# Kernel optimization log

Measured on AMD Instinct MI355X. Metric: run time of the kernel, lower is better.

The kernel has to match this reference:

```python
"""Hybrid streaming encoder trunk: one inference step for two request groups sharing weights.

Each of DEPTH layers (post-norm, DeepNorm residual scaling):
  z = x @ w_in  (one combined input projection, columns split among head groups)
  A: chunked gMLP spatial gating (4 heads x 64 ch, 128-position chunks, lower-triangular W_s)
  B: multi-head latent attention (8 heads, latent 256, decoupled rotary key 32), block-causal CHUNK mask
  C: RG-LRU (4 block-diagonal gate blocks x 64 ch) after width-4 causal depthwise conv, gated by gelu branch
  x = LN(ALPHA * x + concat(A, B, C) @ w_o)
  x = LN(ALPHA * x + ConvFFN(x))   (up-proj -> causal depthwise conv width 3 -> gelu gate * value -> down)

Inputs:
  x_prompt        (BATCH, SEQ, D_MODEL)        first chunks, positions 0..SEQ-1
  x_sample        (DEC_BATCH, DEC_SEQ, D_MODEL) later chunk, positions PAST_LEN..PAST_LEN+DEC_SEQ-1
  cache_kv_latent (DEPTH, DEC_BATCH, PAST_LEN, KV_LORA)   normalised MLA latent rows
  cache_k_rope    (DEPTH, DEC_BATCH, PAST_LEN, ROPE_DIM)  rotated decoupled keys
  state_lru_h     (DEPTH, DEC_BATCH, D_C)                 RG-LRU hidden state
  state_lru_conv  (DEPTH, DEC_BATCH, LRU_CONV-1, D_C)     last conv input rows of RG-LRU branch
  state_ffn_conv  (DEPTH, DEC_BATCH, FFN_CONV-1, 2*D_FF)  last up-projected rows of ConvFFN
  followed by the per-layer weights (leading DEPTH axis).

Output tuple:
  y_prompt        (BATCH, SEQ, D_MODEL)
  y_sample        (DEC_BATCH, DEC_SEQ, D_MODEL)
  p_kv_latent     (DEPTH, BATCH, SEQ, KV_LORA)
  p_k_rope        (DEPTH, BATCH, SEQ, ROPE_DIM)
  p_lru_h         (DEPTH, BATCH, D_C)
  p_lru_conv      (DEPTH, BATCH, LRU_CONV-1, D_C)
  p_ffn_conv      (DEPTH, BATCH, FFN_CONV-1, 2*D_FF)
  s_kv_latent     (DEPTH, DEC_BATCH, DEC_SEQ, KV_LORA)
  s_k_rope        (DEPTH, DEC_BATCH, DEC_SEQ, ROPE_DIM)
  s_gmlp_v        (DEPTH, DEC_BATCH, DEC_SEQ, D_A)   v rows opening the new 128-position gMLP chunk
  s_lru_h         (DEPTH, DEC_BATCH, D_C)
  s_lru_conv      (DEPTH, DEC_BATCH, LRU_CONV-1, D_C)
  s_ffn_conv      (DEPTH, DEC_BATCH, FFN_CONV-1, 2*D_FF)
"""
import jax, jax.numpy as jnp
from jax import lax

D_MODEL = 1024
BATCH = 16
SEQ = 2048
DEPTH = 4
DEC_BATCH = 32
DEC_SEQ = 32
PAST_LEN = 4096

CHUNK = 64
Q_BLOCK = 128
GMLP_CHUNK = 128
D_A = D_MODEL // 4
N_A_HEADS = 4
A_HEAD = D_A // N_A_HEADS
D_B = D_MODEL // 2
N_B_HEADS = 8
V_DIM = D_B // N_B_HEADS
NOPE_DIM = 64
ROPE_DIM = 32
Q_LORA = 384
KV_LORA = 256
ROPE_THETA = 10000.0
ATTN_SCALE = (NOPE_DIM + ROPE_DIM) ** -0.5
D_C = D_MODEL // 4
N_C_BLOCKS = 4
C_HEAD = D_C // N_C_BLOCKS
LRU_CONV = 4
LRU_C = 8.0
D_MIX = D_A + D_B + D_C
IN_SPLITS = (D_A, D_A, Q_LORA, KV_LORA, ROPE_DIM, D_C, D_C)
D_IN = sum(IN_SPLITS)
D_FF = 2816
FFN_CONV = 3
ALPHA = (2.0 * DEPTH) ** 0.25
BETA = (8.0 * DEPTH) ** -0.25
LN_EPS = 1e-5
RMS_EPS = 1e-6


def _split_points(sizes):
    pts, acc = [], 0
    for s in sizes[:-1]:
        acc += s
        pts.append(acc)
    return pts


def layer_norm(x, g, b):
    xf = x.astype(jnp.float32)
    mu = jnp.mean(xf, axis=-1, keepdims=True)
    var = jnp.mean(jnp.square(xf - mu), axis=-1, keepdims=True)
    return ((xf - mu) * lax.rsqrt(var + LN_EPS) * g + b).astype(x.dtype)


def rms_norm(x, g):
    xf = x.astype(jnp.float32)
    ms = jnp.mean(jnp.square(xf), axis=-1, keepdims=True)
    return (xf * lax.rsqrt(ms + RMS_EPS) * g).astype(x.dtype)


def apply_rope(x, pos):
    r = x.shape[-1]
    inv = 1.0 / (ROPE_THETA ** (jnp.arange(0, r, 2, dtype=jnp.float32) / r))
    ang = pos.astype(jnp.float32)[:, None] * inv[None, :]
    cos = jnp.cos(ang)[None, :, None, :]
    sin = jnp.sin(ang)[None, :, None, :]
    xf = x.astype(jnp.float32)
    x1, x2 = xf[..., : r // 2], xf[..., r // 2:]
    return jnp.concatenate([x1 * cos - x2 * sin, x1 * sin + x2 * cos], axis=-1).astype(x.dtype)


def causal_dwconv(x, prev, w, b):
    k = w.shape[0]
    t = x.shape[1]
    xp = jnp.concatenate([prev.astype(x.dtype), x], axis=1)
    y = b + xp[:, 0:t] * w[0]
    for j in range(1, k):
        y = y + xp[:, j:j + t] * w[j]
    return y, xp[:, t:]


def gmlp_spatial_gate(u, v, w_s, b_s):
    bsz, t, _ = v.shape
    ln = min(t, GMLP_CHUNK)
    n = t // ln
    w = jnp.tril(w_s[:, :ln, :ln])
    vb = v.reshape(bsz, n, ln, N_A_HEADS, A_HEAD)
    s = jnp.einsum('hij,bnjhd->bnihd', w, vb) + b_s[:, :ln].T[None, None, :, :, None]
    return u * s.reshape(bsz, t, D_A)


def mla_prompt_attention(q_nope, q_rope, k_nope, k_rope, v):
    bsz, t, h, _ = q_nope.shape
    nb = t // Q_BLOCK
    kchunk = jnp.arange(t) // CHUNK
    neg = jnp.finfo(jnp.float32).min

    def block(args):
        qn, qr, qc = args
        s = (jnp.einsum('bqhd,bkhd->bhqk', qn, k_nope)
             + jnp.einsum('bqhr,bkr->bhqk', qr, k_rope)).astype(jnp.float32) * ATTN_SCALE
        s = jnp.where(kchunk[None, :] <= qc[:, None], s, neg)
        p = jax.nn.softmax(s, axis=-1).astype(v.dtype)
        return jnp.einsum('bhqk,bkhd->bqhd', p, v)

    qn_b = q_nope.reshape(bsz, nb, Q_BLOCK, h, NOPE_DIM).swapaxes(0, 1)
    qr_b = q_rope.reshape(bsz, nb, Q_BLOCK, h, ROPE_DIM).swapaxes(0, 1)
    qc_b = (jnp.arange(t) // CHUNK).reshape(nb, Q_BLOCK)
    out = lax.map(block, (qn_b, qr_b, qc_b))
    return out.swapaxes(0, 1).reshape(bsz, t, h, V_DIM)


def mla_sample_attention(q_nope, q_rope, c_all, kr_all, w_uk, w_uv):
    q_lat = jnp.einsum('bqhd,chd->bqhc', q_nope, w_uk)
    s = (jnp.einsum('bqhc,bkc->bhqk', q_lat, c_all)
         + jnp.einsum('bqhr,bkr->bhqk', q_rope, kr_all)).astype(jnp.float32) * ATTN_SCALE
    p = jax.nn.softmax(s, axis=-1).astype(c_all.dtype)
    o_lat = jnp.einsum('bhqk,bkc->bqhc', p, c_all)
    return jnp.einsum('bqhc,chd->bqhd', o_lat, w_uv)


def linear_recurrence(a, b, h0):
    def combine(left, right):
        a1, b1 = left
        a2, b2 = right
        return a1 * a2, a2 * b1 + b2
    a_cum, b_cum = lax.associative_scan(combine, (a, b), axis=1)
    h = a_cum * h0[:, None, :] + b_cum
    return h, h[:, -1]


def trunk_layer(x, pos, lp, lat_cache, kr_cache, lru_conv_prev, lru_h0, ffn_conv_prev):
    bsz, t, _ = x.shape
    z = x @ lp['w_in']
    u, v, cq, ckv, kr, xc_in, gate_c = jnp.split(z, _split_points(IN_SPLITS), axis=-1)

    u = jax.nn.gelu(u)
    v = jax.nn.gelu(v)
    a_out = gmlp_spatial_gate(u, v, lp['gmlp_w_s'], lp['gmlp_b_s'])

    cq_n = rms_norm(cq, lp['mla_q_norm_g'])
    q = (cq_n @ lp['mla_w_uq']).reshape(bsz, t, N_B_HEADS, NOPE_DIM + ROPE_DIM)
    q_nope = q[..., :NOPE_DIM]
    q_rope = apply_rope(q[..., NOPE_DIM:], pos)
    ckv_n = rms_norm(ckv, lp['mla_kv_norm_g'])
    kr_rot = apply_rope(kr[:, :, None, :], pos)[:, :, 0, :]
    if lat_cache is None:
        k_nope = jnp.einsum('btc,chd->bthd', ckv_n, lp['mla_w_uk'])
        v_b = jnp.einsum('btc,chd->bthd', ckv_n, lp['mla_w_uv'])
        b_out = mla_prompt_attention(q_nope, q_rope, k_nope, kr_rot, v_b)
    else:
        c_all = jnp.concatenate([lat_cache.astype(ckv_n.dtype), ckv_n], axis=1)
        kr_all = jnp.concatenate([kr_cache.astype(kr_rot.dtype), kr_rot], axis=1)
        b_out = mla_sample_attention(q_nope, q_rope, c_all, kr_all, lp['mla_w_uk'], lp['mla_w_uv'])

    xc, lru_conv_new = causal_dwconv(xc_in, lru_conv_prev, lp['lru_conv_w'], lp['lru_conv_b'])
    xb = xc.reshape(bsz, t, N_C_BLOCKS, C_HEAD)
    r = jax.nn.sigmoid(jnp.einsum('btnd,nde->btne', xb, lp['lru_w_r']).reshape(bsz, t, D_C) + lp['lru_b_r'])
    ig = jax.nn.sigmoid(jnp.einsum('btnd,nde->btne', xb, lp['lru_w_i']).reshape(bsz, t, D_C) + lp['lru_b_i'])
    log_a = -LRU_C * r.astype(jnp.float32) * jax.nn.softplus(-lp['lru_lam'].astype(jnp.float32))
    a = jnp.exp(log_a)
    b_in = jnp.sqrt(-jnp.expm1(2.0 * log_a)) * (ig * xc).astype(jnp.float32)
    h, h_last = linear_recurrence(a, b_in, lru_h0.astype(jnp.float32))
    c_out = h.astype(x.dtype) * jax.nn.gelu(gate_c)

    mix = jnp.concatenate([a_out, b_out.reshape(bsz, t, D_B), c_out], axis=-1) @ lp['w_o']
    x = layer_norm(ALPHA * x + mix, lp['ln1_g'], lp['ln1_b'])

    up = x @ lp['ffn_w_up']
    upc, ffn_conv_new = causal_dwconv(up, ffn_conv_prev, lp['ffn_conv_w'], lp['ffn_conv_b'])
    g_ff, val = upc[..., :D_FF], upc[..., D_FF:]
    f = (jax.nn.gelu(g_ff) * val) @ lp['ffn_w_down']
    x = layer_norm(ALPHA * x + f, lp['ln2_g'], lp['ln2_b'])
    return x, v, ckv_n, kr_rot, lru_conv_new, h_last.astype(x.dtype), ffn_conv_new


def setup_inputs(seed: int = 0) -> dict:
    key = jax.random.key(seed)
    ks = iter(jax.random.split(key, 40))
    f32 = jnp.float32

    def nrm(shape, scale):
        return jax.random.normal(next(ks), shape, f32) * scale

    u = jax.random.uniform(next(ks), (DEPTH, D_C), f32, minval=0.9, maxval=0.999)
    a_base = u ** (1.0 / LRU_C)
    lam = jnp.log(a_base) - jnp.log1p(-a_base)
    return {
        'x_prompt': nrm((BATCH, SEQ, D_MODEL), 1.0),
        'x_sample': nrm((DEC_BATCH, DEC_SEQ, D_MODEL), 1.0),
        'cache_kv_latent': nrm((DEPTH, DEC_BATCH, PAST_LEN, KV_LORA), 1.0),
        'cache_k_rope': nrm((DEPTH, DEC_BATCH, PAST_LEN, ROPE_DIM), 1.0),
        'state_lru_h': nrm((DEPTH, DEC_BATCH, D_C), 0.5),
        'state_lru_conv': nrm((DEPTH, DEC_BATCH, LRU_CONV - 1, D_C), 1.0),
        'state_ffn_conv': nrm((DEPTH, DEC_BATCH, FFN_CONV - 1, 2 * D_FF), 1.0),
        'ln1_g': 1.0 + nrm((DEPTH, D_MODEL), 0.02),
        'ln1_b': nrm((DEPTH, D_MODEL), 0.02),
        'ln2_g': 1.0 + nrm((DEPTH, D_MODEL), 0.02),
        'ln2_b': nrm((DEPTH, D_MODEL), 0.02),
        'w_in': nrm((DEPTH, D_MODEL, D_IN), D_MODEL ** -0.5),
        'w_o': nrm((DEPTH, D_MIX, D_MODEL), BETA * D_MIX ** -0.5),
        'gmlp_w_s': nrm((DEPTH, N_A_HEADS, GMLP_CHUNK, GMLP_CHUNK), GMLP_CHUNK ** -0.5),
        'gmlp_b_s': 1.0 + nrm((DEPTH, N_A_HEADS, GMLP_CHUNK), 0.02),
        'mla_q_norm_g': 1.0 + nrm((DEPTH, Q_LORA), 0.02),
        'mla_w_uq': nrm((DEPTH, Q_LORA, N_B_HEADS * (NOPE_DIM + ROPE_DIM)), Q_LORA ** -0.5),
        'mla_kv_norm_g': 1.0 + nrm((DEPTH, KV_LORA), 0.02),
        'mla_w_uk': nrm((DEPTH, KV_LORA, N_B_HEADS, NOPE_DIM), KV_LORA ** -0.5),
        'mla_w_uv': nrm((DEPTH, KV_LORA, N_B_HEADS, V_DIM), KV_LORA ** -0.5),
        'lru_conv_w': nrm((DEPTH, LRU_CONV, D_C), LRU_CONV ** -0.5),
        'lru_conv_b': nrm((DEPTH, D_C), 0.01),
        'lru_w_r': nrm((DEPTH, N_C_BLOCKS, C_HEAD, C_HEAD), C_HEAD ** -0.5),
        'lru_b_r': nrm((DEPTH, D_C), 0.01),
        'lru_w_i': nrm((DEPTH, N_C_BLOCKS, C_HEAD, C_HEAD), C_HEAD ** -0.5),
        'lru_b_i': nrm((DEPTH, D_C), 0.01),
        'lru_lam': lam,
        'ffn_w_up': nrm((DEPTH, D_MODEL, 2 * D_FF), D_MODEL ** -0.5),
        'ffn_conv_w': nrm((DEPTH, FFN_CONV, 2 * D_FF), FFN_CONV ** -0.5),
        'ffn_conv_b': nrm((DEPTH, 2 * D_FF), 0.01),
        'ffn_w_down': nrm((DEPTH, D_FF, D_MODEL), BETA * D_FF ** -0.5),
    }


def reference(x_prompt, x_sample, cache_kv_latent, cache_k_rope, state_lru_h, state_lru_conv,
              state_ffn_conv, ln1_g, ln1_b, ln2_g, ln2_b, w_in, w_o, gmlp_w_s, gmlp_b_s,
              mla_q_norm_g, mla_w_uq, mla_kv_norm_g, mla_w_uk, mla_w_uv, lru_conv_w, lru_conv_b,
              lru_w_r, lru_b_r, lru_w_i, lru_b_i, lru_lam, ffn_w_up, ffn_conv_w, ffn_conv_b,
              ffn_w_down):
    bp, s_len, _ = x_prompt.shape
    t_len = x_sample.shape[1]
    past = cache_kv_latent.shape[2]
    pos_p = jnp.arange(s_len)
    pos_d = past + jnp.arange(t_len)
    zeros_lru_conv = jnp.zeros((bp, LRU_CONV - 1, D_C), x_prompt.dtype)
    zeros_lru_h = jnp.zeros((bp, D_C), x_prompt.dtype)
    zeros_ffn_conv = jnp.zeros((bp, FFN_CONV - 1, 2 * D_FF), x_prompt.dtype)

    xp, xd = x_prompt, x_sample
    p_lat, p_kr, p_h, p_lconv, p_fconv = [], [], [], [], []
    s_lat, s_kr, s_v, s_h, s_lconv, s_fconv = [], [], [], [], [], []
    for l in range(DEPTH):
        lp = {
            'w_in': w_in[l], 'w_o': w_o[l], 'ln1_g': ln1_g[l], 'ln1_b': ln1_b[l],
            'ln2_g': ln2_g[l], 'ln2_b': ln2_b[l], 'gmlp_w_s': gmlp_w_s[l], 'gmlp_b_s': gmlp_b_s[l],
            'mla_q_norm_g': mla_q_norm_g[l], 'mla_w_uq': mla_w_uq[l],
            'mla_kv_norm_g': mla_kv_norm_g[l], 'mla_w_uk': mla_w_uk[l], 'mla_w_uv': mla_w_uv[l],
            'lru_conv_w': lru_conv_w[l], 'lru_conv_b': lru_conv_b[l], 'lru_w_r': lru_w_r[l],
            'lru_b_r': lru_b_r[l], 'lru_w_i': lru_w_i[l], 'lru_b_i': lru_b_i[l], 'lru_lam': lru_lam[l],
            'ffn_w_up': ffn_w_up[l], 'ffn_conv_w': ffn_conv_w[l], 'ffn_conv_b': ffn_conv_b[l],
            'ffn_w_down': ffn_w_down[l],
        }
        xp, _, lat_p, kr_p, lconv_p, h_p, fconv_p = trunk_layer(
            xp, pos_p, lp, None, None, zeros_lru_conv, zeros_lru_h, zeros_ffn_conv)
        xd, v_d, lat_d, kr_d, lconv_d, h_d, fconv_d = trunk_layer(
            xd, pos_d, lp, cache_kv_latent[l], cache_k_rope[l], state_lru_conv[l],
            state_lru_h[l], state_ffn_conv[l])
        p_lat.append(lat_p); p_kr.append(kr_p); p_h.append(h_p)
        p_lconv.append(lconv_p); p_fconv.append(fconv_p)
        s_lat.append(lat_d); s_kr.append(kr_d); s_v.append(v_d); s_h.append(h_d)
        s_lconv.append(lconv_d); s_fconv.append(fconv_d)

    return (xp, xd,
            jnp.stack(p_lat), jnp.stack(p_kr), jnp.stack(p_h), jnp.stack(p_lconv), jnp.stack(p_fconv),
            jnp.stack(s_lat), jnp.stack(s_kr), jnp.stack(s_v), jnp.stack(s_h), jnp.stack(s_lconv),
            jnp.stack(s_fconv))
```

## Files before the change

### kernel.hip

```cpp
#include <hip/hip_runtime.h>
#include <hip/hip_cooperative_groups.h>
#include <cstdio>
#include <cstdint>
namespace cg = cooperative_groups;

typedef _Float16 h16;
typedef _Float16 h8 __attribute__((ext_vector_type(8)));
typedef _Float16 h4 __attribute__((ext_vector_type(4)));
typedef _Float16 h2 __attribute__((ext_vector_type(2)));
typedef float f4 __attribute__((ext_vector_type(4)));
typedef short s4v __attribute__((__vector_size__(8)));
#define LAS __attribute__((address_space(3)))
#define DEVI __device__ __forceinline__

constexpr int DM = 1024, NB = 16, SEQ = 2048, DEPTH = 4, DBATCH = 32, DSEQ = 32, PAST = 4096;
constexpr int MP = NB * SEQ, MS = DBATCH * DSEQ, MT = MP + MS;
constexpr int DIN = 1696, ZW = 1792, DFF = 2816, DFF2 = 5632;
constexpr int QW = 768, KW = 768, VW = 512, QLW = 2304, CSW = 2560, KNW = 288;
constexpr float ALPHA = 1.681792830507429f;
constexpr float QSCALE = 0.14724444f;
constexpr int NPOS = SEQ + DSEQ;

constexpr size_t O_Y = 0;
constexpr size_t O_PLAT = (size_t)MT * DM;
constexpr size_t O_PKR = O_PLAT + (size_t)DEPTH * MP * 256;
constexpr size_t O_PH = O_PKR + (size_t)DEPTH * MP * 32;
constexpr size_t O_PLC = O_PH + (size_t)DEPTH * NB * 256;
constexpr size_t O_PFC = O_PLC + (size_t)DEPTH * NB * 3 * 256;
constexpr size_t O_SLAT = O_PFC + (size_t)DEPTH * NB * 2 * DFF2;
constexpr size_t O_SKR = O_SLAT + (size_t)DEPTH * MS * 256;
constexpr size_t O_SV = O_SKR + (size_t)DEPTH * MS * 32;
constexpr size_t O_SH = O_SV + (size_t)DEPTH * MS * 256;
constexpr size_t O_SLC = O_SH + (size_t)DEPTH * DBATCH * 256;
constexpr size_t O_SFC = O_SLC + (size_t)DEPTH * DBATCH * 3 * 256;
constexpr size_t O_END = O_SFC + (size_t)DEPTH * DBATCH * 2 * DFF2;

constexpr size_t al(size_t x) { return (x + 255) & ~(size_t)255; }
constexpr size_t W_CTR = 0;
constexpr size_t W_PARAMS = 2048;
constexpr size_t W_BAR = 4096;
constexpr size_t W_CD = 4096 + 16384;
constexpr size_t SZ_CD = (size_t)(2 * ZW + 2 * DFF2) * 4;
constexpr size_t W_STATS = W_CD + DEPTH * SZ_CD;
constexpr size_t SZ_STATS = (size_t)MT * 2 * 4;
constexpr size_t W_ZERO_END = W_STATS + (size_t)DEPTH * 2 * SZ_STATS;
constexpr size_t W_ROPE = al(W_ZERO_END);
constexpr size_t W_SP = al(W_ROPE + (size_t)NPOS * 16 * 2 * 4);
constexpr size_t W_WIN = al(W_SP + (size_t)DEPTH * 256 * 4);
constexpr size_t SZ_WIN = (size_t)ZW * 1024 * 2;
constexpr size_t W_WUQ = W_WIN + DEPTH * SZ_WIN;   constexpr size_t SZ_WUQ = (size_t)768 * 384 * 2;
constexpr size_t W_WQL = W_WUQ + DEPTH * SZ_WUQ;   constexpr size_t SZ_WQL = (size_t)2048 * 384 * 2;
constexpr size_t W_WKV = W_WQL + DEPTH * SZ_WQL;   constexpr size_t SZ_WKV = (size_t)1024 * 256 * 2;
constexpr size_t W_WG = W_WKV + DEPTH * SZ_WKV;    constexpr size_t SZ_WG = (size_t)512 * 256 * 2;
constexpr size_t W_WO = W_WG + DEPTH * SZ_WG;      constexpr size_t SZ_WO = (size_t)1024 * 1024 * 2;
constexpr size_t W_WOS = W_WO + DEPTH * SZ_WO;     constexpr size_t SZ_WOS = (size_t)8 * 64 * 256 * 2;
constexpr size_t W_WUP = W_WOS + DEPTH * SZ_WOS;   constexpr size_t SZ_WUP = (size_t)DFF2 * 1024 * 2;
constexpr size_t W_WDN = W_WUP + DEPTH * SZ_WUP;   constexpr size_t SZ_WDN = (size_t)1024 * DFF * 2;
constexpr size_t W_XH = W_WDN + DEPTH * SZ_WDN;
constexpr size_t W_Z = W_XH + (size_t)MT * 1024 * 2;
constexpr size_t W_CQN = W_Z + (size_t)MT * ZW * 2;
constexpr size_t W_CKVN = W_CQN + (size_t)MT * 384 * 2;
constexpr size_t W_XC = W_CKVN + (size_t)MP * 256 * 2;
constexpr size_t W_Q = W_XC + (size_t)MT * 256 * 2;
constexpr size_t W_K = W_Q + (size_t)MP * QW * 2;
constexpr size_t W_V = W_K + (size_t)MP * KW * 2;
constexpr size_t W_A = W_V + (size_t)MP * VW * 2;
constexpr size_t W_B = W_A + (size_t)MT * 256 * 4;
constexpr size_t W_CAT = W_B + (size_t)MT * 256 * 4;
constexpr size_t W_CATS = W_CAT + (size_t)MP * 1024 * 2;
constexpr size_t W_QLAT = W_CATS + (size_t)MS * 1024 * 2;
constexpr size_t W_KNEW = W_QLAT + (size_t)MS * QLW * 2;
constexpr size_t W_PRE = al(W_KNEW + (size_t)MS * KNW * 2);
constexpr size_t W_X1F = W_PRE + (size_t)MT * 1024 * 4;
constexpr size_t W_UP = W_X1F + (size_t)MT * 1024 * 4;
constexpr size_t W_ACT = W_UP + (size_t)MT * DFF2 * 2;
constexpr size_t W_PART = W_ACT + (size_t)MT * DFF * 2;
constexpr size_t SZ_PARTW = 16 * 1024 + 512;
constexpr size_t W_END = W_PART + (size_t)256 * 8 * SZ_PARTW;

struct Params { const float* in[31]; float* out; unsigned char* ws; };

DEVI float gelu_f(float x) { const float u = -2.302208198f * (x + 0.044715f * x * x * x); return x * __builtin_amdgcn_rcpf(1.f + __builtin_amdgcn_exp2f(u)); }
DEVI float sigmoid_f(float x) { return __builtin_amdgcn_rcpf(1.f + __builtin_amdgcn_exp2f(-1.4426950408889634f * x)); }
DEVI h8 pack8(f4 a, f4 b) { h8 r; r[0] = (h16)a[0]; r[1] = (h16)a[1]; r[2] = (h16)a[2]; r[3] = (h16)a[3]; r[4] = (h16)b[0]; r[5] = (h16)b[1]; r[6] = (h16)b[2]; r[7] = (h16)b[3]; return r; }
DEVI h4 pack4(f4 a) { h4 r; r[0] = (h16)a[0]; r[1] = (h16)a[1]; r[2] = (h16)a[2]; r[3] = (h16)a[3]; return r; }
DEVI float shx(float v, int o, int lane) { return __builtin_bit_cast(float, __builtin_amdgcn_ds_bpermute((lane ^ o) << 2, __builtin_bit_cast(int, v))); }
DEVI float wave_sum(float v, int lane) {
#pragma unroll
    for (int o = 1; o < 64; o <<= 1) v += shx(v, o, lane);
    return v;
}
DEVI int opaque_lane() { unsigned ones = ~0u; asm volatile("" : "+s"(ones)); return (int)__builtin_amdgcn_mbcnt_hi(ones, __builtin_amdgcn_mbcnt_lo(ones, 0u)); }
DEVI h4 trrd(LAS unsigned char* p) { s4v r = __builtin_amdgcn_ds_read_tr16_b64_v4i16((LAS s4v*)p); return __builtin_bit_cast(h4, r); }
DEVI h8 cat44(h4 a, h4 b) { return __builtin_shufflevector(a, b, 0, 1, 2, 3, 4, 5, 6, 7); }

constexpr int BM = 256, BK = 64, HALF = 128, HTB = HALF * BK * 2, STAGE_BYTES = 8 * HTB, NXCD = 8, WGM = 8;
DEVI int lds_byte(int r, int c) { const int st = (r >> 4) * 2 + (c >> 5), rr = r & 15, cc = c & 31, ob = rr * 64 + cc * 2; return st * 1024 + (ob ^ (((ob >> 9) & 1) << 5)); }
DEVI void stage_rc(int b, int& R, int& C) { const int st = b / 1024, sb = b % 1024, swz = sb ^ (((sb >> 9) & 1) << 5); R = (st >> 1) * 16 + swz / 64; C = (st & 1) * 32 + (swz % 64) / 2; }
DEVI int perm32(int rho) { const int n = rho >> 4, i = rho & 15; return 8 * (i >> 2) + 4 * n + (i & 3); }
struct Unit { int pm, pn; };
struct Gemm { const h16* A; const h16* Bt; int M, N, K, lda, ldb; };
struct StaticOrder {
    int nM, nN, nwg, G, c;
    DEVI void init(int M, int N, int G_, int c_) { nM = M / BM; nN = N / BM; nwg = nM * nN; G = G_; c = c_; }
    DEVI bool next(int i, Unit& u) const {
        if (c < 0) return false;
        const long L = (long)i * G + c; if (L >= nwg) return false;
        int wgid = (int)L; { const int q = nwg / NXCD, r = nwg % NXCD, xcd = wgid % NXCD, off = wgid / NXCD; wgid = (xcd < r ? xcd * (q + 1) : r * (q + 1) + (xcd - r) * q) + off; }
        const int nig = WGM * nN, gid = wgid / nig, fm = gid * WGM, gsz = (nM - fm) < WGM ? (nM - fm) : WGM;
        u.pm = fm + ((wgid % nig) % gsz); u.pn = (wgid % nig) / gsz; return true;
    }
};
template <class Epi>
DEVI void gemm_phase(LAS unsigned char* lds, const Gemm g, const StaticOrder& S, const Epi& E, const int tid) {
    const int wid = __builtin_amdgcn_readfirstlane(tid >> 6), lane = tid & 63, wr = wid >> 2, wc = wid & 3, fr = lane & 15, fq = lane >> 4;
    const int K = g.K, nt = K / BK;
    unsigned voffA[2], voffB[2];
#pragma unroll
    for (int i = 0; i < 2; ++i) { int R, C; stage_rc(tid * 16 + i * 8192, R, C); const int Rb = Epi::PERM ? ((R & ~31) + perm32(R & 31)) : R;
        voffA[i] = (unsigned)(R * g.lda + C) * 2u; voffB[i] = (unsigned)(Rb * g.ldb + C) * 2u; }
    const size_t kstep = (size_t)(BK * 2);
    const size_t hstepA = (size_t)HALF * g.lda * 2, hstepB = (size_t)HALF * g.ldb * 2;
    const size_t tstepA = 2 * hstepA, tstepB = 2 * hstepB;
    const unsigned ldsw = (unsigned)wid * 1024u;
    const int aoff = lds_byte(wr * 64 + fr, fq * 8), boff = lds_byte(wc * 32 + fr, fq * 8);
#define PG8_SA(b, h) (((b) * 2 + (h)) * HTB)
#define PG8_SB(b, h) ((4 + (b) * 2 + (h)) * HTB)
#define PG8_STAGE(bufoff, gbase, voff) do { _Pragma("unroll") for (int _i = 0; _i < 2; ++_i) \
        __builtin_amdgcn_global_load_lds((const unsigned*)((const char*)(gbase) + (voff)[_i]), (LAS unsigned*)(lds + (bufoff) + ldsw + _i * 8192), 16, 0, 0); } while (0)
#define PG8_LDA(dst, b, h) do { _Pragma("unroll") for (int m = 0; m < 4; ++m) _Pragma("unroll") for (int k = 0; k < 2; ++k) dst[m][k] = *(const LAS h8*)(lds + PG8_SA(b, h) + aoff + m * 2048 + k * 1024); } while (0)
#define PG8_LDB(dst, b, h) do { _Pragma("unroll") for (int n = 0; n < 2; ++n) _Pragma("unroll") for (int k = 0; k < 2; ++k) dst[n][k] = *(const LAS h8*)(lds + PG8_SB(b, h) + boff + n * 2048 + k * 1024); } while (0)
#define PG8_MMA(ai, bj, At, Bt) do { __builtin_amdgcn_s_setprio(1); _Pragma("unroll") for (int m = 0; m < 4; ++m) _Pragma("unroll") for (int n = 0; n < 2; ++n) _Pragma("unroll") for (int k = 0; k < 2; ++k) \
        acc[ai][bj][m][n] = __builtin_amdgcn_mfma_f32_16x16x32_f16(Bt[n][k], At[m][k], acc[ai][bj][m][n], 0, 0, 0); __builtin_amdgcn_s_setprio(0); } while (0)
#define PG8_WAIT_V(n) asm volatile("s_waitcnt vmcnt(" #n ")" ::: "memory")
#define PG8_WAIT_L(n) asm volatile("s_waitcnt lgkmcnt(" #n ")" ::: "memory")
#define PG8_BAR __builtin_amdgcn_s_barrier()
#define PG8_SCHED __builtin_amdgcn_sched_barrier(0)
    Unit cur, nxt; int ui = 0;
    if (!S.next(0, cur)) return;
    f4 acc[2][2][4][2];
#pragma unroll
    for (int a = 0; a < 2; ++a)
#pragma unroll
        for (int b = 0; b < 2; ++b)
#pragma unroll
            for (int m = 0; m < 4; ++m)
#pragma unroll
                for (int n = 0; n < 2; ++n) acc[a][b][m][n] = (f4){0.f, 0.f, 0.f, 0.f};
    h8 At[4][2], B0[2][2], B1[2][2];
    const char* cA = (const char*)g.A + (size_t)cur.pm * tstepA; const char* cB = (const char*)g.Bt + (size_t)cur.pn * tstepB;
    PG8_STAGE(PG8_SB(0, 0), cB, voffB); PG8_STAGE(PG8_SA(0, 0), cA, voffA); PG8_STAGE(PG8_SB(0, 1), cB + hstepB, voffB); PG8_STAGE(PG8_SA(0, 1), cA + hstepA, voffA);
    if (wr == 1) PG8_BAR;
    PG8_WAIT_V(4); PG8_BAR;
    PG8_STAGE(PG8_SB(1, 0), cB + kstep, voffB); PG8_STAGE(PG8_SA(1, 0), cA + kstep, voffA); PG8_STAGE(PG8_SB(1, 1), cB + hstepB + kstep, voffB);
    PG8_WAIT_V(6); PG8_BAR;
    for (;;) {
        const bool has_next = S.next(ui + 1, nxt);
        const char* nA = has_next ? (const char*)g.A + (size_t)nxt.pm * tstepA : cA; const char* nB = has_next ? (const char*)g.Bt + (size_t)nxt.pn * tstepB : cB;
        for (int t = 0; t < nt; t += 2) {
            const bool last = (t == nt - 2);
            const char* a1 = cA + (size_t)(t + 1) * kstep;
            const char* a2 = last ? nA : cA + (size_t)(t + 2) * kstep; const char* b2 = last ? nB : cB + (size_t)(t + 2) * kstep;
            const char* a3 = a2 + kstep; const char* b3 = b2 + kstep;
            PG8_LDB(B0, 0, 0); PG8_SCHED; PG8_LDA(At, 0, 0); PG8_STAGE(PG8_SA(1, 1), a1 + hstepA, voffA);
            PG8_WAIT_L(8); PG8_BAR; PG8_WAIT_L(0); PG8_MMA(0, 0, At, B0); PG8_BAR; PG8_SCHED;
            PG8_LDB(B1, 0, 1); PG8_STAGE(PG8_SB(0, 0), b2, voffB);
            PG8_BAR; PG8_WAIT_L(0); PG8_MMA(0, 1, At, B1); PG8_BAR;
            PG8_LDA(At, 0, 1); PG8_STAGE(PG8_SA(0, 0), a2, voffA);
            PG8_BAR; PG8_WAIT_L(0); PG8_MMA(1, 0, At, B0); PG8_BAR; PG8_SCHED;
            PG8_STAGE(PG8_SB(0, 1), b2 + hstepB, voffB);
            PG8_WAIT_V(6); PG8_BAR; PG8_MMA(1, 1, At, B1); PG8_BAR;
            PG8_LDB(B0, 1, 0); PG8_SCHED; PG8_LDA(At, 1, 0); PG8_STAGE(PG8_SA(0, 1), a2 + hstepA, voffA);
            PG8_WAIT_L(8); PG8_BAR; PG8_WAIT_L(0); PG8_MMA(0, 0, At, B0); PG8_BAR; PG8_SCHED;
            PG8_LDB(B1, 1, 1); PG8_STAGE(PG8_SB(1, 0), b3, voffB);
            PG8_BAR; PG8_WAIT_L(0); PG8_MMA(0, 1, At, B1); PG8_BAR;
            PG8_LDA(At, 1, 1); PG8_STAGE(PG8_SA(1, 0), a3, voffA);
            PG8_BAR; PG8_WAIT_L(0); PG8_MMA(1, 0, At, B0); PG8_BAR; PG8_SCHED;
            PG8_STAGE(PG8_SB(1, 1), b3 + hstepB, voffB);
            PG8_WAIT_V(6); PG8_BAR; PG8_MMA(1, 1, At, B1); PG8_BAR;
        }
        { int t2 = tid; asm volatile("" : "+v"(t2)); const int l2 = t2 & 63; E(acc, cur, wr, wc, l2 & 15, l2 >> 4); }
        if (!has_next) break;
#pragma unroll
        for (int a = 0; a < 2; ++a)
#pragma unroll
            for (int b = 0; b < 2; ++b)
#pragma unroll
                for (int m = 0; m < 4; ++m)
#pragma unroll
                    for (int n = 0; n < 2; ++n) acc[a][b][m][n] = (f4){0.f, 0.f, 0.f, 0.f};
        cur = nxt; cA = nA; cB = nB; ++ui;
    }
    PG8_WAIT_V(0);
    if (wr == 0) PG8_BAR;
    PG8_BAR;
#undef PG8_SA
#undef PG8_SB
#undef PG8_STAGE
#undef PG8_LDA
#undef PG8_LDB
#undef PG8_MMA
#undef PG8_WAIT_V
#undef PG8_WAIT_L
#undef PG8_BAR
#undef PG8_SCHED
}

typedef f4 Acc[2][2][4][2];
#define EPI_ROWS for (int ai = 0; ai < 2; ++ai) _Pragma("unroll") for (int m = 0; m < 4; ++m)

#define ROW_OF(r) (rowb + ((r) >> 2) * HALF + ((r) & 3) * 16)
struct EpiZ {
    static constexpr bool PERM = true;
    h16* z; float* sv; const float* st; const float* cv; const float* dv; bool fold;
    DEVI void operator()(const Acc& acc, const Unit& u, int wr, int wc, int fr, int fq) const {
        const int rowb = u.pm * BM + wr * 64 + fr, colb = u.pn * BM + wc * 32 + fq * 8;
        float mean[8], rstd[8]; f4 c[2][2], d[2][2];
#pragma unroll
        for (int r = 0; r < 8; ++r) { mean[r] = 0.f; rstd[r] = 1.f; }
#pragma unroll
        for (int bj = 0; bj < 2; ++bj)
#pragma unroll
            for (int n = 0; n < 2; ++n) { c[bj][n] = (f4){0.f, 0.f, 0.f, 0.f}; d[bj][n] = c[bj][n]; }
        if (fold) {
#pragma unroll
            for (int r = 0; r < 8; ++r) { const int row = ROW_OF(r); const float sm = st[2 * row], sq = st[2 * row + 1]; mean[r] = sm * (1.f / DM); rstd[r] = rsqrtf(sq * (1.f / DM) - mean[r] * mean[r] + 1e-5f); }
#pragma unroll
            for (int bj = 0; bj < 2; ++bj)
#pragma unroll
                for (int n = 0; n < 2; ++n) { c[bj][n] = *(const f4*)(cv + colb + bj * HALF + 4 * n); d[bj][n] = *(const f4*)(dv + colb + bj * HALF + 4 * n); } }
#pragma unroll
        for (int bj = 0; bj < 2; ++bj) { const int col = colb + bj * HALF; const bool act = col < 512 || (col >= 1440 && col < 1696);
#pragma unroll
            for (int r = 0; r < 8; ++r) { const int row = ROW_OF(r);
                f4 v0 = (acc[r >> 2][bj][r & 3][0] - c[bj][0] * mean[r]) * rstd[r] + d[bj][0], v1 = (acc[r >> 2][bj][r & 3][1] - c[bj][1] * mean[r]) * rstd[r] + d[bj][1];
                if (act) {
#pragma unroll
                    for (int e = 0; e < 4; ++e) { v0[e] = gelu_f(v0[e]); v1[e] = gelu_f(v1[e]); } }
                *(h8*)(z + (size_t)row * ZW + col) = pack8(v0, v1);
                if (row >= MP && col >= 256 && col < 512) { float* o = sv + (size_t)(row - MP) * 256 + (col - 256); *(f4*)o = v0; *(f4*)(o + 4) = v1; } } }
    }
};
struct EpiQ {
    static constexpr bool PERM = true;
    h16* q; h16* qlat; const float* ropec; const float* ropes;
    DEVI void operator()(const Acc& acc, const Unit& u, int wr, int wc, int fr, int fq) const {
        const bool samp = u.pm * BM >= MP;
        if (u.pn < 2) { if (samp) return;
#pragma unroll
            EPI_ROWS { const int row = u.pm * BM + ai * HALF + wr * 64 + m * 16 + fr;
#pragma unroll
                for (int bj = 0; bj < 2; ++bj) { const int col = u.pn * BM + bj * HALF + wc * 32 + fq * 8;
                    *(h8*)(q + (size_t)row * QW + (col >> 6) * 96 + (col & 63)) = pack8(acc[ai][bj][m][0] * QSCALE, acc[ai][bj][m][1] * QSCALE); } }
        } else {
            const int j = wc * 32 + fq * 8, head = j >> 4, i0 = j & 15; const int rowb = u.pm * BM + wr * 64 + fr;
#pragma unroll
            for (int r = 0; r < 8; ++r) { const int row = ROW_OF(r); const int pidx = samp ? SEQ + ((row - MP) & 31) : (row & (SEQ - 1));
                const size_t po = samp ? (W_QLAT - W_Q) / 2 + (size_t)(row - MP) * QLW + head * 288 + 256 + i0 : (size_t)row * QW + head * 96 + 64 + i0;
#pragma unroll
                for (int n = 0; n < 2; ++n) { const f4 cc = *(const f4*)(ropec + pidx * 16 + i0 + 4 * n), ss = *(const f4*)(ropes + pidx * 16 + i0 + 4 * n);
                    const f4 a0 = acc[r >> 2][0][r & 3][n], b0 = acc[r >> 2][1][r & 3][n];
                    *(h4*)(q + po + 4 * n) = pack4((a0 * cc - b0 * ss) * QSCALE); *(h4*)(q + po + 16 + 4 * n) = pack4((a0 * ss + b0 * cc) * QSCALE); } }
        }
    }
};
struct EpiKV {
    static constexpr bool PERM = true;
    h16* k; h16* v;
    DEVI void operator()(const Acc& acc, const Unit& u, int wr, int wc, int fr, int fq) const {
#pragma unroll
        EPI_ROWS { const int row = u.pm * BM + ai * HALF + wr * 64 + m * 16 + fr;
#pragma unroll
            for (int bj = 0; bj < 2; ++bj) { const int col = u.pn * BM + bj * HALF + wc * 32 + fq * 8; const h8 o = pack8(acc[ai][bj][m][0], acc[ai][bj][m][1]);
                if (u.pn < 2) *(h8*)(k + (size_t)row * KW + (col >> 6) * 96 + (col & 63)) = o; else *(h8*)(v + (size_t)row * VW + (col - 512)) = o; } }
    }
};
DEVI float one_minus_exp(float x) {
    const float pser = -x * (1.f + x * (0.5f + x * (0.16666667f + x * (0.041666668f + x * (0.0083333338f + x * 0.0013888889f)))));
    return x > -0.25f ? pser : 1.f - __builtin_amdgcn_exp2f(1.4426950408889634f * x);
}
struct EpiGate {
    static constexpr bool PERM = false;
    const h16* xc; float* a; float* b; const float* br; const float* bi; const float* sp;
    DEVI void operator()(const Acc& acc, const Unit& u, int wr, int wc, int fr, int fq) const {
        const int rowb = u.pm * BM + wr * 64 + fr, chb = u.pn * 128 + wc * 32 + fq * 4;
        f4 vbr[2], vbi[2], vsp[2]; h4 xv[2][8];
#pragma unroll
        for (int n = 0; n < 2; ++n) { const int ch = chb + n * 16; vbr[n] = *(const f4*)(br + ch); vbi[n] = *(const f4*)(bi + ch); vsp[n] = *(const f4*)(sp + ch) * -8.f;
#pragma unroll
            for (int r = 0; r < 8; ++r) xv[n][r] = *(const h4*)(xc + (size_t)ROW_OF(r) * 256 + ch); }
#pragma unroll
        for (int n = 0; n < 2; ++n) { const int ch = chb + n * 16;
#pragma unroll
            for (int r = 0; r < 8; ++r) { const int row = ROW_OF(r); f4 oa, ob;
#pragma unroll
                for (int e = 0; e < 4; ++e) { const float rg = sigmoid_f(acc[r >> 2][0][r & 3][n][e] + vbr[n][e]), ig = sigmoid_f(acc[r >> 2][1][r & 3][n][e] + vbi[n][e]);
                    const float la = rg * vsp[n][e]; oa[e] = __builtin_amdgcn_exp2f(1.4426950408889634f * la); ob[e] = __builtin_amdgcn_sqrtf(one_minus_exp(2.f * la)) * (ig * (float)xv[n][r][e]); }
                *(f4*)(a + (size_t)row * 256 + ch) = oa; *(f4*)(b + (size_t)row * 256 + ch) = ob; } }
    }
};
struct EpiQlat {
    static constexpr bool PERM = true;
    h16* qlat;
    DEVI void operator()(const Acc& acc, const Unit& u, int wr, int wc, int fr, int fq) const {
#pragma unroll
        EPI_ROWS { const int row = u.pm * BM + ai * HALF + wr * 64 + m * 16 + fr;
#pragma unroll
            for (int bj = 0; bj < 2; ++bj) { const int c = bj * HALF + wc * 32 + fq * 8;
                *(h8*)(qlat + (size_t)row * QLW + u.pn * 288 + c) = pack8(acc[ai][bj][m][0] * QSCALE, acc[ai][bj][m][1] * QSCALE); } }
    }
};
struct EpiRes {
    static constexpr bool PERM = true;
    h16* xh; const float* pst; const float* g; const float* b; bool ln; float* ost;
    DEVI void operator()(const Acc& acc, const Unit& u, int wr, int wc, int fr, int fq) const {
        const int rowb = u.pm * BM + wr * 64 + fr, colb = u.pn * BM + wc * 32 + fq * 8, lane = fq * 16 + fr;
        f4 gv[4], bv[4]; float mean[8], rstd[8];
#pragma unroll
        for (int k = 0; k < 4; ++k) { const int col = colb + (k >> 1) * HALF + (k & 1) * 4; gv[k] = ln ? *(const f4*)(g + col) : (f4){1.f, 1.f, 1.f, 1.f}; bv[k] = ln ? *(const f4*)(b + col) : (f4){0.f, 0.f, 0.f, 0.f}; }
#pragma unroll
        for (int r = 0; r < 8; ++r) { mean[r] = 0.f; rstd[r] = 1.f;
            if (ln) { const int row = ROW_OF(r); const float sm = pst[2 * row], sq = pst[2 * row + 1]; mean[r] = sm * (1.f / DM); rstd[r] = rsqrtf(sq * (1.f / DM) - mean[r] * mean[r] + 1e-5f); } }
        h8 cur[2], nxt[2];
#pragma unroll
        for (int bj = 0; bj < 2; ++bj) cur[bj] = *(const h8*)(xh + (size_t)ROW_OF(0) * DM + colb + bj * HALF);
#pragma unroll
        for (int r = 0; r < 8; ++r) { const int row = ROW_OF(r);
            if (r < 7) {
#pragma unroll
                for (int bj = 0; bj < 2; ++bj) nxt[bj] = *(const h8*)(xh + (size_t)ROW_OF(r + 1) * DM + colb + bj * HALF); }
            float s1 = 0.f, s2 = 0.f;
#pragma unroll
            for (int bj = 0; bj < 2; ++bj) { f4 y[2];
#pragma unroll
                for (int n = 0; n < 2; ++n) { const int k = bj * 2 + n;
                    const f4 xv = (f4){(float)cur[bj][4 * n], (float)cur[bj][4 * n + 1], (float)cur[bj][4 * n + 2], (float)cur[bj][4 * n + 3]};
                    y[n] = ((xv - mean[r]) * rstd[r] * gv[k] + bv[k]) * ALPHA + acc[r >> 2][bj][r & 3][n];
                    s1 += (y[n][0] + y[n][1]) + (y[n][2] + y[n][3]); s2 += (y[n][0] * y[n][0] + y[n][1] * y[n][1]) + (y[n][2] * y[n][2] + y[n][3] * y[n][3]); }
                *(h8*)(xh + (size_t)row * DM + colb + bj * HALF) = pack8(y[0], y[1]); }
            s1 += shx(s1, 16, lane); s2 += shx(s2, 16, lane); s1 += shx(s1, 32, lane); s2 += shx(s2, 32, lane);
            if (fq == 0) { atomicAdd(ost + 2 * row, s1); atomicAdd(ost + 2 * row + 1, s2); }
#pragma unroll
            for (int bj = 0; bj < 2; ++bj) cur[bj] = nxt[bj]; }
    }
};
struct EpiUp {
    static constexpr bool PERM = true;
    h16* up; float* pfc; size_t sdelta; const float* st; const float* cv; const float* dv; int rowoff;
    DEVI void operator()(const Acc& acc, const Unit& u, int wr, int wc, int fr, int fq) const {
        const int rowb = rowoff + u.pm * BM + wr * 64 + fr, colb = u.pn * BM + wc * 32 + fq * 8;
        float mean[8], rstd[8]; f4 c[2][2], d[2][2];
#pragma unroll
        for (int r = 0; r < 8; ++r) { const int row = ROW_OF(r); const float sm = st[2 * row], sq = st[2 * row + 1]; mean[r] = sm * (1.f / DM); rstd[r] = rsqrtf(sq * (1.f / DM) - mean[r] * mean[r] + 1e-5f); }
#pragma unroll
        for (int bj = 0; bj < 2; ++bj)
#pragma unroll
            for (int n = 0; n < 2; ++n) { c[bj][n] = *(const f4*)(cv + colb + bj * HALF + 4 * n); d[bj][n] = *(const f4*)(dv + colb + bj * HALF + 4 * n); }
#pragma unroll
        for (int r = 0; r < 8; ++r) { const int row = ROW_OF(r);
            bool has_st; size_t so;
            if (row < MP) { const int t = row & (SEQ - 1); has_st = t >= SEQ - 2; so = ((size_t)(row >> 11) * 2 + (t - (SEQ - 2))) * DFF2; }
            else { const int rs = row - MP, t = rs & 31; has_st = t >= DSEQ - 2; so = sdelta + ((size_t)(rs >> 5) * 2 + (t - (DSEQ - 2))) * DFF2; }
#pragma unroll
            for (int bj = 0; bj < 2; ++bj) { const int col = colb + bj * HALF;
                const f4 v0 = (acc[r >> 2][bj][r & 3][0] - c[bj][0] * mean[r]) * rstd[r] + d[bj][0], v1 = (acc[r >> 2][bj][r & 3][1] - c[bj][1] * mean[r]) * rstd[r] + d[bj][1];
                *(h8*)(up + (size_t)row * DFF2 + col) = pack8(v0, v1);
                if (has_st) { float* sp = pfc + so + col; *(f4*)sp = v0; *(f4*)(sp + 4) = v1; } } }
    }
};

template <int MODE>
DEVI void transpose_item(const float* W, int ldw, int nblk, h16* WT, int ldd, LAS float* scr, int item, int lane, const float* gs = nullptr, const float* bs = nullptr, float* csum = nullptr, float* dsum = nullptr) {
    const int kb = item / nblk, nb = item % nblk, k0 = 64 * kb, n0 = 32 * nb;
    int nsrc = n0 + (lane & 31);
    if (MODE == 1) { const int n = nsrc; if (n < 512) nsrc = (n >> 6) * 96 + (n & 63); else if (n < 640) nsrc = ((n - 512) >> 4) * 96 + 64 + ((n - 512) & 15); else nsrc = ((n - 640) >> 4) * 96 + 80 + ((n - 640) & 15); }
    float cs = 0.f, ds = 0.f;
#pragma unroll 8
    for (int i = 0; i < 32; ++i) { const int kk = 2 * i + (lane >> 5); float w = W[(size_t)(k0 + kk) * ldw + nsrc]; if (gs) { ds += bs[k0 + kk] * w; w *= gs[k0 + kk]; cs += w; } scr[kk * 33 + (lane & 31)] = w; }
    if (gs && csum) { atomicAdd(csum + nsrc, cs); atomicAdd(dsum + nsrc, ds); }
    __builtin_amdgcn_fence(__ATOMIC_RELEASE, "wavefront"); asm volatile("s_waitcnt lgkmcnt(0)" ::: "memory");
    const int c = lane & 7;
#pragma unroll
    for (int j = 0; j < 4; ++j) { const int n = (lane >> 3) + 8 * j; const LAS float* s = scr + (8 * c) * 33 + n;
        h8 o; o[0] = (h16)s[0 * 33]; o[1] = (h16)s[1 * 33]; o[2] = (h16)s[2 * 33]; o[3] = (h16)s[3 * 33]; o[4] = (h16)s[4 * 33]; o[5] = (h16)s[5 * 33]; o[6] = (h16)s[6 * 33]; o[7] = (h16)s[7 * 33];
        *(h8*)(WT + (size_t)(n0 + n) * ldd + k0 + 8 * c) = o; }
    asm volatile("s_waitcnt lgkmcnt(0)" ::: "memory");
}

template <int NKS, int NCT, int NQS, int KSTR>
DEVI void attn_qk(LAS unsigned char* kbase, const h8 (&qf)[NQS][NKS], f4 (&o)[NQS][NCT], float (&mrow)[NQS], float (&lrow)[NQS], h8 (&pf)[NQS][2], const int nkt, const int lane) {
    const int fr = lane & 15, g = lane >> 4;
    f4 s[NQS][4];
#pragma unroll
    for (int qs = 0; qs < NQS; ++qs)
#pragma unroll
        for (int kt = 0; kt < 4; ++kt) s[qs][kt] = (f4){-1e30f, -1e30f, -1e30f, -1e30f};
#pragma unroll
    for (int kt = 0; kt < 4; ++kt) if (kt < nkt) {
#pragma unroll
        for (int qs = 0; qs < NQS; ++qs) s[qs][kt] = (f4){0.f, 0.f, 0.f, 0.f};
#pragma unroll
        for (int ks = 0; ks < NKS; ++ks) { const h8 kf = *(const LAS h8*)(kbase + (kt * 16 + fr) * KSTR + ks * 64 + g * 16);
#pragma unroll
            for (int qs = 0; qs < NQS; ++qs) s[qs][kt] = __builtin_amdgcn_mfma_f32_16x16x32_f16(kf, qf[qs][ks], s[qs][kt], 0, 0, 0); } }
    __builtin_amdgcn_sched_barrier(0);
#pragma unroll
    for (int qs = 0; qs < NQS; ++qs) {
        float mx = -1e30f;
#pragma unroll
        for (int kt = 0; kt < 4; ++kt)
#pragma unroll
            for (int e = 0; e < 4; ++e) mx = fmaxf(mx, s[qs][kt][e]);
        mx = fmaxf(mx, shx(mx, 16, lane)); mx = fmaxf(mx, shx(mx, 32, lane));
        const float mnew = fmaxf(mrow[qs], mx), alpha = __builtin_amdgcn_exp2f(mrow[qs] - mnew); mrow[qs] = mnew;
        float ps = 0.f;
#pragma unroll
        for (int kt = 0; kt < 4; ++kt)
#pragma unroll
            for (int e = 0; e < 4; ++e) { const float p = __builtin_amdgcn_exp2f(s[qs][kt][e] - mnew); s[qs][kt][e] = p; ps += p; }
        lrow[qs] = lrow[qs] * alpha + ps;
#pragma unroll
        for (int ct = 0; ct < NCT; ++ct) o[qs][ct] *= alpha;
#pragma unroll
        for (int k2 = 0; k2 < 2; ++k2) pf[qs][k2] = pack8(s[qs][2 * k2], s[qs][2 * k2 + 1]);
    }
    __builtin_amdgcn_sched_barrier(0);
}
template <int NCT, int NQS, int VSTR>
DEVI void attn_pv(LAS unsigned char* vbase, f4 (&o)[NQS][NCT], const h8 (&pf)[NQS][2], const int nkt, const int lane) {
    const int fr = lane & 15, g = lane >> 4, q_ = fr >> 2, p_ = fr & 3;
#pragma unroll
    for (int k2 = 0; k2 < 2; ++k2) if (2 * k2 < nkt) {
#pragma unroll
        for (int ct = 0; ct < NCT; ++ct) {
            const h4 lo = trrd(vbase + (32 * k2 + 4 * g + q_) * VSTR + (16 * ct + 4 * p_) * 2);
            const h4 hi = trrd(vbase + (32 * k2 + 16 + 4 * g + q_) * VSTR + (16 * ct + 4 * p_) * 2);
            const h8 vf = cat44(lo, hi);
#pragma unroll
            for (int qs = 0; qs < NQS; ++qs) o[qs][ct] = __builtin_amdgcn_mfma_f32_16x16x32_f16(vf, pf[qs][k2], o[qs][ct], 0, 0, 0); } }
    __builtin_amdgcn_sched_barrier(0);
}
template <int NKS, int NCT, int NQS, int KSTR, int VSTR>
DEVI void attn_tile(LAS unsigned char* kbase, LAS unsigned char* vbase, const h8 (&qf)[NQS][NKS], f4 (&o)[NQS][NCT], float (&mrow)[NQS], float (&lrow)[NQS], const int nkt, const int lane) {
    h8 pf[NQS][2];
    attn_qk<NKS, NCT, NQS, KSTR>(kbase, qf, o, mrow, lrow, pf, nkt, lane);
    attn_pv<NCT, NQS, VSTR>(vbase, o, pf, nkt, lane);
}


DEVI void conv_gate_items(unsigned it_begin, unsigned it_end, unsigned it_step, const int rseg, const h16* up, h16* act, const float* fw, const float* fb, const float* stf) {
    constexpr int NCG = DFF / 8;
    for (unsigned it = it_begin; it < it_end; it += it_step) { const int seg = (int)(it / (unsigned)NCG), cg = (int)(it - (unsigned)seg * NCG), j0 = cg * 8, row0 = seg * rseg;
        const bool samp = row0 >= MP; const int t0 = samp ? ((row0 - MP) & 31) : (row0 & (SEQ - 1)), bb = (row0 - MP) >> 5;
        const f4 bg0 = *(const f4*)(fb + j0), bg1 = *(const f4*)(fb + j0 + 4), bv0 = *(const f4*)(fb + DFF + j0), bv1 = *(const f4*)(fb + DFF + j0 + 4);
        f4 wg0[3], wg1[3], wv0[3], wv1[3];
#pragma unroll
        for (int j = 0; j < 3; ++j) { const float* wj = fw + (size_t)j * DFF2; wg0[j] = *(const f4*)(wj + j0); wg1[j] = *(const f4*)(wj + j0 + 4); wv0[j] = *(const f4*)(wj + DFF + j0); wv1[j] = *(const f4*)(wj + DFF + j0 + 4); }
        f4 ag0, ag1, av0, av1, bg0_, bg1_, bv0_, bv1_;
        if (t0 > 0) { const h16* u2 = up + (size_t)(row0 - 2) * DFF2; const h16* u1 = u2 + DFF2;
            const h8 a = *(const h8*)(u2 + j0), c = *(const h8*)(u2 + DFF + j0), d = *(const h8*)(u1 + j0), e = *(const h8*)(u1 + DFF + j0);
            ag0 = (f4){(float)a[0], (float)a[1], (float)a[2], (float)a[3]}; ag1 = (f4){(float)a[4], (float)a[5], (float)a[6], (float)a[7]};
            av0 = (f4){(float)c[0], (float)c[1], (float)c[2], (float)c[3]}; av1 = (f4){(float)c[4], (float)c[5], (float)c[6], (float)c[7]};
            bg0_ = (f4){(float)d[0], (float)d[1], (float)d[2], (float)d[3]}; bg1_ = (f4){(float)d[4], (float)d[5], (float)d[6], (float)d[7]};
            bv0_ = (f4){(float)e[0], (float)e[1], (float)e[2], (float)e[3]}; bv1_ = (f4){(float)e[4], (float)e[5], (float)e[6], (float)e[7]}; }
        else if (samp) { const float* s2 = stf + (size_t)bb * 2 * DFF2; const float* s1 = s2 + DFF2;
            ag0 = *(const f4*)(s2 + j0); ag1 = *(const f4*)(s2 + j0 + 4); av0 = *(const f4*)(s2 + DFF + j0); av1 = *(const f4*)(s2 + DFF + j0 + 4);
            bg0_ = *(const f4*)(s1 + j0); bg1_ = *(const f4*)(s1 + j0 + 4); bv0_ = *(const f4*)(s1 + DFF + j0); bv1_ = *(const f4*)(s1 + DFF + j0 + 4); }
        else { ag0 = ag1 = av0 = av1 = bg0_ = bg1_ = bv0_ = bv1_ = (f4){0.f, 0.f, 0.f, 0.f}; }
        const h16* ur = up + (size_t)row0 * DFF2 + j0; h16* ar = act + (size_t)row0 * DFF + j0;
#pragma unroll 4
        for (int r = 0; r < rseg; ++r) { const h8 a = *(const h8*)(ur + (size_t)r * DFF2), c = *(const h8*)(ur + (size_t)r * DFF2 + DFF);
            const f4 cg0 = (f4){(float)a[0], (float)a[1], (float)a[2], (float)a[3]}, cg1 = (f4){(float)a[4], (float)a[5], (float)a[6], (float)a[7]};
            const f4 cv0 = (f4){(float)c[0], (float)c[1], (float)c[2], (float)c[3]}, cv1 = (f4){(float)c[4], (float)c[5], (float)c[6], (float)c[7]};
            const f4 g0 = bg0 + ag0 * wg0[0] + bg0_ * wg0[1] + cg0 * wg0[2], g1 = bg1 + ag1 * wg1[0] + bg1_ * wg1[1] + cg1 * wg1[2];
            const f4 v0 = bv0 + av0 * wv0[0] + bv0_ * wv0[1] + cv0 * wv0[2], v1 = bv1 + av1 * wv1[0] + bv1_ * wv1[1] + cv1 * wv1[2];
            h8 o;
#pragma unroll
            for (int e = 0; e < 4; ++e) { o[e] = (h16)(gelu_f(g0[e]) * v0[e]); o[4 + e] = (h16)(gelu_f(g1[e]) * v1[e]); }
            *(h8*)(ar + (size_t)r * DFF) = o;
            ag0 = bg0_; ag1 = bg1_; av0 = bv0_; av1 = bv1_; bg0_ = cg0; bg1_ = cg1; bv0_ = cv0; bv1_ = cv1; } }
}


#define XB_TMO      128
#define XB_XCNT(j)  (256  + 64 * (j))
#define XB_XSUB(j)  (1280 + 64 * (j))
#define XB_XGEN(j)  (2304 + 64 * (j))
#define XB_TOP      3328
#define XB_TOPGEN   3392
#define XCD_BAR_WORDS 3456
#define XB_SPIN_CAP (1u << 18)
DEVI unsigned xb_ld(unsigned* p)              { return __hip_atomic_load(p, __ATOMIC_RELAXED, __HIP_MEMORY_SCOPE_AGENT); }
DEVI unsigned xb_add(unsigned* p, unsigned v) { return __hip_atomic_fetch_add(p, v, __ATOMIC_RELAXED, __HIP_MEMORY_SCOPE_AGENT); }
DEVI unsigned xb_xcc_id() { return (unsigned)__builtin_amdgcn_s_getreg((3 << 11) | 20) & 0xFu; }
#define XB_SPIN(cond, bar) do { unsigned _sp = 0; while (cond) { __builtin_amdgcn_s_sleep(1); \
    if ((++_sp & 255u) == 0u) { if (xb_ld(&(bar)[XB_TMO])) break; if (_sp > XB_SPIN_CAP) { atomicAdd(&(bar)[XB_TMO], 1u); break; } } } } while (0)
DEVI void xb_complete(unsigned* bar, unsigned x, unsigned& nloc, unsigned& nx, unsigned G) {
    unsigned sum, cnt, mine, sp = 0u;
    for (;;) {
        sum = 0u; cnt = 0u; mine = 0u;
#pragma unroll
        for (unsigned j = 0; j < 16; ++j) { const unsigned c = xb_ld(&bar[XB_XCNT(j)]); sum += c; cnt += (c > 0u) ? 1u : 0u; mine = (j == x) ? c : mine; }
        if (sum == G) break;
        __builtin_amdgcn_s_sleep(1);
        if ((++sp & 255u) == 0u) { if (xb_ld(&bar[XB_TMO])) break; if (sp > XB_SPIN_CAP) { atomicAdd(&bar[XB_TMO], 1u); break; } }
    }
    nloc = mine > 0u ? mine : 1u; nx = cnt > 0u ? cnt : 1u;
}
DEVI void xbar(unsigned* bar, volatile LAS unsigned* st, int tid, unsigned G) {
    asm volatile("s_waitcnt vmcnt(0)" ::: "memory");
    __syncthreads();
    if (tid == 0) {
        const unsigned x = xb_xcc_id();
        __builtin_amdgcn_s_waitcnt(0);
        unsigned nloc = st[0], nx = st[1];
        if (nloc == 0u) { xb_complete(bar, x, nloc, nx, G); st[0] = nloc; st[1] = nx; }
        const unsigned old = xb_add(&bar[XB_XSUB(x)], 1u);
        const unsigned gen = old / nloc;
        if (old + 1u == (gen + 1u) * nloc) {
            __builtin_amdgcn_fence(__ATOMIC_RELEASE, "agent");
            asm volatile("s_waitcnt vmcnt(0)" ::: "memory");
            const unsigned og = xb_add(&bar[XB_TOP], 1u);
            const unsigned tg = og / nx;
            if (og + 1u == (tg + 1u) * nx) xb_add(&bar[XB_TOPGEN], 1u);
            else XB_SPIN(xb_ld(&bar[XB_TOPGEN]) == tg, bar);
            __builtin_amdgcn_fence(__ATOMIC_ACQUIRE, "agent");
            xb_add(&bar[XB_XGEN(x)], 1u);
            asm volatile("s_waitcnt vmcnt(0)" ::: "memory");
        } else {
            XB_SPIN(xb_ld(&bar[XB_XGEN(x)]) == gen, bar);
            __builtin_amdgcn_fence(__ATOMIC_ACQUIRE, "agent");
            asm volatile("s_waitcnt vmcnt(0)" ::: "memory");
        }
    }
    __syncthreads();
}
#ifndef PHM
#define PHM 0xFFFFFFFFu
#endif
#ifndef DBL
#define DBL 0u
#endif
#define NREP(k) (((DBL >> (k)) & 1u) ? 2 : 1)
__global__ void __launch_bounds__(512, 2) trunk_fwd(Params p) {
    extern __shared__ __attribute__((aligned(16))) unsigned char shm_raw[];
    LAS unsigned char* lds = (LAS unsigned char*)shm_raw;
    __shared__ uint4 s_ctl;
#define s_item (*(LAS int*)&s_ctl)
    cg::grid_group grid = cg::this_grid();
    const int wave_s = __builtin_amdgcn_readfirstlane((int)threadIdx.x >> 6);
    if (threadIdx.x == 0) { s_ctl = make_uint4(0u, 0u, 0u, 0u); (void)xb_add((unsigned*)(p.ws + W_BAR) + XB_XCNT(xb_xcc_id()), 1u); }
    __syncthreads();
#define GSYNC() do { const __attribute__((address_space(4))) Params* kq = (const __attribute__((address_space(4))) Params*)__builtin_amdgcn_kernarg_segment_ptr(); asm volatile("" : "+s"(kq)); \
        unsigned Gq = gridDim.x; asm volatile("" : "+s"(Gq)); xbar((unsigned*)(kq->ws + W_BAR), (volatile LAS unsigned*)&s_ctl + 1, wave_s * 64 + opaque_lane(), Gq); } while (0)
#define PH_BEGIN \
    int tid = wave_s * 64 + opaque_lane(); asm volatile("" : "+v"(tid)); \
    int bid = blockIdx.x, G = gridDim.x, lq = l; asm volatile("" : "+s"(bid), "+s"(G), "+s"(lq)); \
    const int lane = tid & 63, wave = __builtin_amdgcn_readfirstlane(tid >> 6); \
    const int gw = bid * 8 + wave, NGW = G * 8; const size_t gtid = (size_t)bid * 512 + tid, NGT = (size_t)G * 512; \
    const __attribute__((address_space(4))) Params* kp = (const __attribute__((address_space(4))) Params*)__builtin_amdgcn_kernarg_segment_ptr(); asm volatile("" : "+s"(kp)); \
    unsigned char* ws = kp->ws; float* out = kp->out; \
    (void)lane; (void)wave; (void)gw; (void)NGW; (void)gtid; (void)NGT; (void)out; (void)lq;
#define WSP(T, off) ((T*)(ws + (off)))
    for (int rep = 0; rep < NREP(0); ++rep) if (PHM & 1u) {
        int tid = wave_s * 64 + opaque_lane(); asm volatile("" : "+v"(tid));
        const int bid = blockIdx.x, G = gridDim.x, lane = tid & 63, wave = __builtin_amdgcn_readfirstlane(tid >> 6);
        const int gw = bid * 8 + wave, NGW = G * 8; const size_t gtid = (size_t)bid * 512 + tid, NGT = (size_t)G * 512;
        unsigned char* ws = p.ws;
        h16* xh = WSP(h16, W_XH); float* ropec = WSP(float, W_ROPE); float* ropes = ropec + NPOS * 16;
        for (size_t i = gtid; i < (size_t)MT * DM / 8; i += NGT) { const size_t e = i * 8; const float* src = e < (size_t)MP * DM ? p.in[0] + e : p.in[1] + (e - (size_t)MP * DM);
            *(h8*)(xh + e) = pack8(*(const f4*)src, *(const f4*)(src + 4)); }
        for (size_t i = gtid; i < (size_t)NPOS * 16; i += NGT) { const int pi = (int)(i >> 4), fi = (int)(i & 15); const double pos = pi < SEQ ? (double)pi : (double)(PAST + pi - SEQ);
            const double ang = pos * exp(-(double)fi / 16.0 * 9.210340371976184); ropec[i] = (float)cos(ang); ropes[i] = (float)sin(ang); }
        for (size_t i = gtid; i < (size_t)DEPTH * 256; i += NGT) WSP(float, W_SP)[i] = log1pf(expf(-p.in[26][i]));
        LAS float* scr = (LAS float*)(lds + wave * 8448);
        for (int l = 0; l < DEPTH; ++l) {
            h16* wt_in = WSP(h16, W_WIN + l * SZ_WIN); h16* wt_uq = WSP(h16, W_WUQ + l * SZ_WUQ); h16* wt_kv = WSP(h16, W_WKV + l * SZ_WKV);
            h16* wt_o = WSP(h16, W_WO + l * SZ_WO); h16* wt_os = WSP(h16, W_WOS + l * SZ_WOS); h16* wt_up = WSP(h16, W_WUP + l * SZ_WUP); h16* wt_dn = WSP(h16, W_WDN + l * SZ_WDN);
            h16* wt_ql = WSP(h16, W_WQL + l * SZ_WQL); h16* wt_g = WSP(h16, W_WG + l * SZ_WG);
            const float* w_in = p.in[11] + (size_t)l * DM * DIN; const float* w_o = p.in[12] + (size_t)l * DM * DM; const float* w_uq = p.in[16] + (size_t)l * 384 * 768;
            const float* w_uk = p.in[18] + (size_t)l * 256 * 512; const float* w_uv = p.in[19] + (size_t)l * 256 * 512; const float* w_up = p.in[27] + (size_t)l * DM * DFF2; const float* w_dn = p.in[30] + (size_t)l * DFF * DM;
            const float* w_r = p.in[22] + (size_t)l * 4 * 64 * 64; const float* w_i = p.in[24] + (size_t)l * 4 * 64 * 64;
            for (int it = gw; it < 16 * 53; it += NGW) transpose_item<0>(w_in, DIN, 53, wt_in, 1024, scr, it, lane, l > 0 ? p.in[9] + (l - 1) * DM : nullptr, l > 0 ? p.in[10] + (l - 1) * DM : nullptr, rep ? nullptr : WSP(float, W_CD + l * SZ_CD), WSP(float, W_CD + l * SZ_CD) + ZW);
            for (int it = gw; it < 6 * 24; it += NGW) transpose_item<1>(w_uq, 768, 24, wt_uq, 384, scr, it, lane);
            for (int it = gw; it < 4 * 16; it += NGW) transpose_item<0>(w_uk, 512, 16, wt_kv, 256, scr, it, lane);
            for (int it = gw; it < 4 * 16; it += NGW) transpose_item<0>(w_uv, 512, 16, wt_kv + 512 * 256, 256, scr, it, lane);
            for (int it = gw; it < 16 * 32; it += NGW) transpose_item<0>(w_o, 1024, 32, wt_o, 1024, scr, it, lane);
            for (int it = gw; it < 16 * 176; it += NGW) transpose_item<0>(w_up, DFF2, 176, wt_up, 1024, scr, it, lane, p.in[7] + l * DM, p.in[8] + l * DM, rep ? nullptr : WSP(float, W_CD + l * SZ_CD) + 2 * ZW, WSP(float, W_CD + l * SZ_CD) + 2 * ZW + DFF2);
            for (int it = gw; it < 44 * 32; it += NGW) transpose_item<0>(w_dn, 1024, 32, wt_dn, DFF, scr, it, lane);
            for (size_t i = gtid; i < (size_t)(ZW - DIN) * 1024 / 8; i += NGT) *(h8*)(wt_in + (size_t)DIN * 1024 + i * 8) = (h8){0, 0, 0, 0, 0, 0, 0, 0};
            for (size_t i = gtid; i < (size_t)512 * 256; i += NGT) { const int n = (int)(i >> 8), k = (int)(i & 255); const int pn = n >> 8, jj = n & 127, isI = (n >> 7) & 1, ch = pn * 128 + jj;
                float v = 0.f; if ((k >> 6) == (ch >> 6)) v = (isI ? w_i : w_r)[((ch >> 6) * 64 + (k & 63)) * 64 + (ch & 63)];
                wt_g[i] = (h16)v; }
            for (int it = gw; it < 8 * 24 * 16; it += NGW) { const int hh = it / (24 * 16), kt = (it / 16) % 24, ct = it % 16, fr = lane & 15, g4 = lane >> 4;
                f4 accq = (f4){0.f, 0.f, 0.f, 0.f};
#pragma unroll
                for (int ks = 0; ks < 2; ++ks) { const float* ap = w_uq + (size_t)(16 * kt + fr) * 768 + hh * 96 + 32 * ks + 8 * g4; const float* bp = w_uk + (size_t)(16 * ct + fr) * 512 + hh * 64 + 32 * ks + 8 * g4;
                    accq = __builtin_amdgcn_mfma_f32_16x16x32_f16(pack8(*(const f4*)ap, *(const f4*)(ap + 4)), pack8(*(const f4*)bp, *(const f4*)(bp + 4)), accq, 0, 0, 0); }
                *(h4*)(wt_ql + (size_t)(hh * 256 + 16 * ct + fr) * 384 + 16 * kt + 4 * g4) = pack4(accq); }
            for (size_t i = gtid; i < (size_t)8 * 64 * 256; i += NGT) { const int c = (int)(i & 255), hd = (int)(i >> 8); wt_os[i] = (h16)w_uv[(size_t)c * 512 + hd]; }
        }
    }
    grid.sync();

    for (int l = 0; l < DEPTH; ++l) {
        for (int rep = 0; rep < NREP(1); ++rep) if (PHM & (1u << 1)) { PH_BEGIN
          Gemm g{WSP(h16, W_XH), WSP(h16, W_WIN + lq * SZ_WIN), MT, ZW, 1024, 1024, 1024}; StaticOrder S; S.init(MT, ZW, G, bid); const int lp = lq > 0 ? lq - 1 : 0; EpiZ E{WSP(h16, W_Z), out + O_SV + (size_t)lq * MS * 256, WSP(float, W_STATS + (size_t)(lp * 2 + 1) * SZ_STATS), WSP(float, W_CD + lq * SZ_CD), WSP(float, W_CD + lq * SZ_CD) + ZW, lq > 0}; gemm_phase(lds, g, S, E, tid); }
        GSYNC();

        for (int rep = 0; rep < NREP(2); ++rep) if (PHM & (1u << 2)) { PH_BEGIN
            const float* qn_g = kp->in[15] + lq * 384; const float* kvn_g = kp->in[17] + lq * 256;
            const float* cw = kp->in[20] + (size_t)lq * 4 * 256; const float* cb = kp->in[21] + lq * 256; const float* stc = kp->in[5] + (size_t)lq * DBATCH * 3 * 256;
            const h16* z = WSP(h16, W_Z); h16* cqn = WSP(h16, W_CQN); h16* ckvn = WSP(h16, W_CKVN); h16* knew = WSP(h16, W_KNEW); h16* kb = WSP(h16, W_K); h16* xc = WSP(h16, W_XC);
            const float* ropec = WSP(float, W_ROPE); const float* ropes = ropec + NPOS * 16;
            for (int row = gw; row < MT; row += NGW) {
                const h16* zr = z + (size_t)row * ZW; const bool samp = row >= MP; const int rs = row - MP;
                const int t = samp ? (rs & 31) : (row & (SEQ - 1)), bb = samp ? (rs >> 5) : (row >> 11);
                { float v[6]; float ss = 0.f;
#pragma unroll
                    for (int i = 0; i < 3; ++i) { const h2 x = *(const h2*)(zr + 512 + 2 * lane + 128 * i); v[2 * i] = (float)x[0]; v[2 * i + 1] = (float)x[1]; ss += v[2 * i] * v[2 * i] + v[2 * i + 1] * v[2 * i + 1]; }
                    const float rr = rsqrtf(wave_sum(ss, lane) * (1.f / 384.f) + 1e-6f);
#pragma unroll
                    for (int i = 0; i < 3; ++i) { const int c = 2 * lane + 128 * i; h2 o; o[0] = (h16)(v[2 * i] * rr * qn_g[c]); o[1] = (h16)(v[2 * i + 1] * rr * qn_g[c + 1]); *(h2*)(cqn + (size_t)row * 384 + c) = o; } }
                { const h4 x = *(const h4*)(zr + 896 + 4 * lane); f4 v; float ss = 0.f;
#pragma unroll
                    for (int e = 0; e < 4; ++e) { v[e] = (float)x[e]; ss += v[e] * v[e]; }
                    const float rr = rsqrtf(wave_sum(ss, lane) * (1.f / 256.f) + 1e-6f); const f4 gg = *(const f4*)(kvn_g + 4 * lane); v = v * rr * gg;
                    if (!samp) { *(f4*)(out + O_PLAT + ((size_t)lq * MP + row) * 256 + 4 * lane) = v; *(h4*)(ckvn + (size_t)row * 256 + 4 * lane) = pack4(v); }
                    else { *(f4*)(out + O_SLAT + ((size_t)lq * MS + rs) * 256 + 4 * lane) = v; *(h4*)(knew + (size_t)rs * KNW + 4 * lane) = pack4(v); } }
                if (lane < 16) { const int pidx = samp ? SEQ + t : t; const float c = ropec[pidx * 16 + lane], s = ropes[pidx * 16 + lane];
                    const float x1 = (float)zr[1152 + lane], x2 = (float)zr[1168 + lane], o1 = x1 * c - x2 * s, o2 = x1 * s + x2 * c;
                    if (!samp) { float* o = out + O_PKR + ((size_t)lq * MP + row) * 32; o[lane] = o1; o[16 + lane] = o2;
                        h16* kr = kb + (size_t)row * KW + 64;
#pragma unroll
                        for (int hh = 0; hh < 8; ++hh) { kr[hh * 96 + lane] = (h16)o1; kr[hh * 96 + 16 + lane] = (h16)o2; } }
                    else { float* o = out + O_SKR + ((size_t)lq * MS + rs) * 32; o[lane] = o1; o[16 + lane] = o2; knew[(size_t)rs * KNW + 256 + lane] = (h16)o1; knew[(size_t)rs * KNW + 272 + lane] = (h16)o2; } }
                { const int c = 4 * lane; f4 accv = *(const f4*)(cb + c);
#pragma unroll
                    for (int j = 0; j < 4; ++j) { const int tau = t - 3 + j; f4 xv;
                        if (tau >= 0) { const h4 x = *(const h4*)(zr - (ptrdiff_t)(3 - j) * ZW + 1184 + c); xv = (f4){(float)x[0], (float)x[1], (float)x[2], (float)x[3]}; }
                        else if (samp) xv = *(const f4*)(stc + ((size_t)bb * 3 + (3 + tau)) * 256 + c);
                        else xv = (f4){0.f, 0.f, 0.f, 0.f};
                        accv += xv * *(const f4*)(cw + j * 256 + c);
                        if (j == 3) { const int T = samp ? DSEQ : SEQ; if (t >= T - 3) { float* o = samp ? out + O_SLC + (((size_t)lq * DBATCH + bb) * 3 + (t - (T - 3))) * 256 : out + O_PLC + (((size_t)lq * NB + bb) * 3 + (t - (T - 3))) * 256; *(f4*)(o + c) = xv; } } }
                    *(h4*)(xc + (size_t)row * 256 + c) = pack4(accv); }
            }
        }
        GSYNC();

        for (int rep = 0; rep < NREP(3); ++rep) if (PHM & (1u << 3)) { PH_BEGIN
          Gemm g{WSP(h16, W_CQN), WSP(h16, W_WUQ + lq * SZ_WUQ), MT, 768, 384, 384, 384}; StaticOrder S; S.init(MT, 768, G, bid);
          EpiQ E{WSP(h16, W_Q), WSP(h16, W_QLAT), WSP(float, W_ROPE), WSP(float, W_ROPE) + NPOS * 16}; gemm_phase(lds, g, S, E, tid); }
        for (int rep = 0; rep < NREP(4); ++rep) if (PHM & (1u << 4)) { PH_BEGIN
          Gemm g{WSP(h16, W_CKVN), WSP(h16, W_WKV + lq * SZ_WKV), MP, 1024, 256, 256, 256}; StaticOrder S; S.init(MP, 1024, G, (bid + G - (396 % G)) % G); EpiKV E{WSP(h16, W_K), WSP(h16, W_V)}; gemm_phase(lds, g, S, E, tid); }
        for (int rep = 0; rep < NREP(5); ++rep) if (PHM & (1u << 5)) { PH_BEGIN
          Gemm g{WSP(h16, W_XC), WSP(h16, W_WG + lq * SZ_WG), MT, 512, 256, 256, 256}; StaticOrder S; S.init(MT, 512, G, (bid + G - (908 % G)) % G);
          EpiGate E{WSP(h16, W_XC), WSP(float, W_A), WSP(float, W_B), kp->in[23] + lq * 256, kp->in[25] + lq * 256, WSP(float, W_SP) + lq * 256}; gemm_phase(lds, g, S, E, tid); }
        for (int rep = 0; rep < NREP(6); ++rep) if (PHM & (1u << 6)) { PH_BEGIN
          Gemm g{WSP(h16, W_CQN) + (size_t)MP * 384, WSP(h16, W_WQL + lq * SZ_WQL), MS, 2048, 384, 384, 384}; StaticOrder S; S.init(MS, 2048, G, (bid + G - (1172 % G)) % G); EpiQlat E{WSP(h16, W_QLAT)}; gemm_phase(lds, g, S, E, tid); }
        for (int rep = 0; rep < NREP(7); ++rep) if (PHM & (1u << 7)) { PH_BEGIN
            const float* gw_s = kp->in[13] + (size_t)lq * 4 * 128 * 128; const float* gb_s = kp->in[14] + (size_t)lq * 4 * 128;
            const h16* z = WSP(h16, W_Z); h16* cat = WSP(h16, W_CAT); h16* cats = WSP(h16, W_CATS);
            const int fr = lane & 15, g4 = lane >> 4, q_ = fr >> 2, p_ = fr & 3;
            for (int item = (bid + G - (1204 % G)) % G; item < 1024 + 128; item += G) {
                const bool samp = item >= 1024; const int head = item & 3; const int ci = samp ? (item - 1024) >> 2 : item >> 2;
                const int R0 = samp ? MP + ci * 32 : ci * 128, L = samp ? 32 : 128;
                __syncthreads();
                for (int id = tid; id < L * 8; id += 512) { const int j = id >> 3, part = id & 7; *(LAS h8*)(lds + j * 144 + part * 16) = *(const h8*)(z + (size_t)(R0 + j) * ZW + 256 + head * 64 + part * 8); }
                __syncthreads();
                const int i0 = 16 * wave;
                if (i0 < L) {
                    f4 sacc[4];
#pragma unroll
                    for (int ct = 0; ct < 4; ++ct) sacc[ct] = (f4){0.f, 0.f, 0.f, 0.f};
                    const int i = i0 + fr;
#pragma unroll
                    for (int ks = 0; ks < 4; ++ks) if (32 * ks <= i0 + 15 && 32 * ks < L) {
                        const int j0 = 32 * ks + 8 * g4; const float* wp = gw_s + ((size_t)head * 128 + i) * 128 + j0; const f4 w0 = *(const f4*)wp, w1 = *(const f4*)(wp + 4);
                        h8 wf;
#pragma unroll
                        for (int e = 0; e < 4; ++e) { wf[e] = (h16)((j0 + e <= i) ? w0[e] : 0.f); wf[4 + e] = (h16)((j0 + 4 + e <= i) ? w1[e] : 0.f); }
#pragma unroll
                        for (int ct = 0; ct < 4; ++ct) { const h4 lo = trrd(lds + (32 * ks + 8 * g4 + q_) * 144 + (16 * ct + 4 * p_) * 2), hi = trrd(lds + (32 * ks + 8 * g4 + 4 + q_) * 144 + (16 * ct + 4 * p_) * 2);
                            sacc[ct] = __builtin_amdgcn_mfma_f32_16x16x32_f16(wf, cat44(lo, hi), sacc[ct], 0, 0, 0); } }
#pragma unroll
                    for (int jx = 0; jx < 4; ++jx) { const int ii = i0 + 4 * g4 + jx; const float bs = gb_s[head * 128 + ii]; const size_t r = (size_t)R0 + ii;
#pragma unroll
                        for (int ct = 0; ct < 4; ++ct) { const int d = head * 64 + 16 * ct + fr; const float uval = (float)z[r * ZW + d]; const h16 o = (h16)(uval * (sacc[ct][jx] + bs));
                            cat[r * 1024 + d] = o; } }
                }
            }
            __syncthreads();
        }
        GSYNC();

        for (int rep = 0; rep < NREP(8); ++rep) if (PHM & (1u << 8)) { PH_BEGIN
            unsigned* counter = WSP(unsigned, W_CTR) + lq * 16 + rep * 8;
            constexpr int N_SA = 256, N_PA = 1024, N_PS = 128, N_SS = 16, N_WO = 16, N_UP = 88, N_ALL = N_SA + N_PA + N_PS + N_SS + N_WO + N_UP, Q_WO = N_PS + N_SS + N_SA + 256, Q_UP = Q_WO + N_WO + 256;
            unsigned* wdone = WSP(unsigned, W_CTR) + 800 + lq * 8 + rep * 4;
            unsigned* sdone = WSP(unsigned, W_CTR) + 768 + lq * 2 + rep;
            for (;;) {
                __syncthreads();
                if (tid == 0) s_item = (int)atomicAdd(counter, 1u);
                __syncthreads();
                const int qi = s_item;
                if (qi >= N_ALL) break;
                int tix = tid; asm volatile("" : "+v"(tix));
                const int ln = tix & 63, fr = ln & 15, g4 = ln >> 4;
                const int qj = qi < Q_WO ? qi : (qi < Q_WO + N_WO ? -1 : (qi < Q_UP ? qi - N_WO : (qi < Q_UP + N_UP ? -2 : qi - N_WO - N_UP)));
                const int item = qj < 0 ? qj : (qj < N_PS + N_SS ? qj + N_SA + N_PA : qj - (N_PS + N_SS));
                if (item == -2) {
                    const int ui = qi - Q_UP, pnl = ui / 22, pnc = ui - pnl * 22;
                    if (tix == 0) { unsigned sp = 0; while (xb_ld(wdone + pnl) < 4u) { __builtin_amdgcn_s_sleep(4); if (++sp > (1u << 22)) break; }
                        __builtin_amdgcn_fence(__ATOMIC_ACQUIRE, "agent"); asm volatile("s_waitcnt vmcnt(0)" ::: "memory"); }
                    __syncthreads();
                    const int ro = (MP / BM + pnl) * BM;
                    Gemm g{WSP(h16, W_XH) + (size_t)ro * DM, WSP(h16, W_WUP + lq * SZ_WUP), BM, DFF2, 1024, 1024, 1024}; StaticOrder S; S.init(BM, DFF2, 22, pnc);
                    EpiUp E{WSP(h16, W_UP), out + O_PFC + (size_t)lq * NB * 2 * DFF2, (O_SFC + (size_t)lq * DBATCH * 2 * DFF2) - (O_PFC + (size_t)lq * NB * 2 * DFF2), WSP(float, W_STATS + (size_t)(lq * 2) * SZ_STATS), WSP(float, W_CD + lq * SZ_CD) + 2 * ZW, WSP(float, W_CD + lq * SZ_CD) + 2 * ZW + DFF2, ro};
                    gemm_phase(lds, g, S, E, tix);
                } else if (item < 0) {
                    if (tix == 0) { unsigned sp = 0; while (xb_ld(sdone) < 80u) { __builtin_amdgcn_s_sleep(4); if (++sp > (1u << 22)) break; }
                        __builtin_amdgcn_fence(__ATOMIC_ACQUIRE, "agent"); asm volatile("s_waitcnt vmcnt(0)" ::: "memory"); }
                    __syncthreads();
                    const int wi = qi - Q_WO, lp = lq > 0 ? lq - 1 : 0; const size_t ro = (size_t)(MP / BM + (wi >> 2)) * BM;
                    Gemm g{WSP(h16, W_CAT) + ro * 1024, WSP(h16, W_WO + lq * SZ_WO), BM, 1024, 1024, 1024, 1024}; StaticOrder S; S.init(BM, 1024, 4, wi & 3);
                    EpiRes E{WSP(h16, W_XH) + ro * DM, WSP(float, W_STATS + (size_t)(lp * 2 + 1) * SZ_STATS) + 2 * ro, kp->in[9] + lp * DM, kp->in[10] + lp * DM, lq > 0, WSP(float, W_STATS + (size_t)(lq * 2) * SZ_STATS) + 2 * ro};
                    gemm_phase(lds, g, S, E, tix);
                    __syncthreads();
                    if (tix == 0) { __builtin_amdgcn_fence(__ATOMIC_RELEASE, "agent"); asm volatile("s_waitcnt vmcnt(0)" ::: "memory"); (void)xb_add(wdone + (wi >> 2), 1u); }
                } else if (item < N_SA) {
                    constexpr int KS = 592;
                    const float* clat = kp->in[2] + (size_t)lq * DBATCH * PAST * 256; const float* ckr = kp->in[3] + (size_t)lq * DBATCH * PAST * 32;
                    const h16* qlat = WSP(h16, W_QLAT); const h16* knew = WSP(h16, W_KNEW); h16* cats = WSP(h16, W_CATS);
                    const int b = item >> 3, hg = (item >> 2) & 1, sp = item & 3, head = 4 * hg + (wave >> 1), tq = 16 * (wave & 1) + fr, t0 = sp * 16;
                    h8 qf[1][9];
#pragma unroll
                    for (int ks = 0; ks < 9; ++ks) qf[0][ks] = *(const h8*)(qlat + (size_t)(b * 32 + tq) * QLW + head * 288 + 32 * ks + 8 * g4);
                    f4 o[1][16]; float mrow[1] = {-1e30f}, lrow[1] = {0.f};
#pragma unroll
                    for (int ct = 0; ct < 16; ++ct) o[0][ct] = (f4){0.f, 0.f, 0.f, 0.f};
                    const float* lb = clat + (size_t)b * PAST * 256 + (size_t)(t0 * 64 + (tix >> 6)) * 256 + (tix & 63) * 4; const float* rb = ckr + (size_t)b * PAST * 32 + (size_t)(t0 * 64 + (tix >> 3)) * 32 + (tix & 7) * 4;
                    const int wl = (tix >> 6) * KS + (tix & 63) * 8, wr_ = (tix >> 3) * KS + 512 + (tix & 7) * 8;
                    f4 pl[4]; f4 pr;
#pragma unroll
                    for (int hf = 0; hf < 2; ++hf) {
#pragma unroll
                        for (int i = 0; i < 4; ++i) pl[i] = *(const f4*)(lb + (size_t)(hf * 4 + i) * 8 * 256);
#pragma unroll
                        for (int i = 0; i < 4; ++i) *(LAS h4*)(lds + wl + (hf * 4 + i) * 8 * KS) = pack4(pl[i]); }
                    pr = *(const f4*)rb;
                    *(LAS h4*)(lds + wr_) = pack4(pr);
                    __syncthreads();
                    for (int t = 0; t < 16; ++t) {
                        LAS unsigned char* cur = lds + (t & 1) * (64 * KS); LAS unsigned char* nxt = lds + ((t + 1) & 1) * (64 * KS);
                        const bool more = t + 1 < 16;
                        if (more) {
#pragma unroll
                            for (int i = 0; i < 4; ++i) pl[i] = *(const f4*)(lb + ((size_t)(t + 1) * 64 + i * 8) * 256);
                            pr = *(const f4*)(rb + (size_t)(t + 1) * 64 * 32);
                        }
                        h8 pf[1][2];
                        attn_qk<9, 16, 1, KS>(cur, qf, o, mrow, lrow, pf, 4, ln);
                        if (more) {
#pragma unroll
                            for (int i = 0; i < 4; ++i) *(LAS h4*)(nxt + wl + i * 8 * KS) = pack4(pl[i]);
                            *(LAS h4*)(nxt + wr_) = pack4(pr);
#pragma unroll
                            for (int i = 0; i < 4; ++i) pl[i] = *(const f4*)(lb + ((size_t)(t + 1) * 64 + (4 + i) * 8) * 256);
                        }
                        attn_pv<16, 1, KS>(cur, o, pf, 4, ln);
                        if (more) {
#pragma unroll
                            for (int i = 0; i < 4; ++i) *(LAS h4*)(nxt + wl + (4 + i) * 8 * KS) = pack4(pl[i]);
                        } else if (sp == 3) {
                            for (int id = tix; id < 32 * 36; id += 512) { const int key = id / 36, part = id % 36; *(LAS h8*)(nxt + key * KS + part * 16) = *(const h8*)(knew + (size_t)(b * 32 + key) * KNW + part * 8); }
                        }
                        __syncthreads();
                    }
                    if (sp == 3) attn_tile<9, 16, 1, KS, KS>(lds, lds, qf, o, mrow, lrow, 2, ln);
                    { unsigned char* pw = ws + W_PART + ((size_t)item * 8 + wave) * SZ_PARTW;
#pragma unroll
                      for (int ct = 0; ct < 16; ++ct) *(f4*)(pw + ct * 1024 + ln * 16) = o[0][ct];
                      *(float*)(pw + 16384 + ln * 4) = mrow[0]; *(float*)(pw + 16640 + ln * 4) = lrow[0]; }
                    asm volatile("s_waitcnt vmcnt(0)" ::: "memory");
                    __syncthreads();
                    if (tix == 0) { __builtin_amdgcn_fence(__ATOMIC_RELEASE, "agent"); asm volatile("s_waitcnt vmcnt(0)" ::: "memory");
                        const unsigned old = xb_add(WSP(unsigned, W_CTR) + 256 + lq * 64 + rep * 512 + (item >> 2), 1u);
                        if (old == 3u) { __builtin_amdgcn_fence(__ATOMIC_ACQUIRE, "agent"); asm volatile("s_waitcnt vmcnt(0)" ::: "memory"); }
                        *((LAS int*)&s_ctl + 3) = (int)old; }
                    __syncthreads();
                    if (*((LAS int*)&s_ctl + 3) == 3) {
                        const unsigned char* p0 = ws + W_PART + ((size_t)(item & ~3) * 8 + wave) * SZ_PARTW;
                        float mi[4], M = -1e30f;
#pragma unroll
                        for (int i = 0; i < 4; ++i) { mi[i] = *(const float*)(p0 + (size_t)i * 8 * SZ_PARTW + 16384 + ln * 4); M = fmaxf(M, mi[i]); }
                        float L = 0.f;
#pragma unroll
                        for (int i = 0; i < 4; ++i) { mi[i] = __builtin_amdgcn_exp2f(mi[i] - M); L += mi[i] * *(const float*)(p0 + (size_t)i * 8 * SZ_PARTW + 16640 + ln * 4); }
                        L += shx(L, 16, ln); L += shx(L, 32, ln); const float inv = 1.f / L;
                        h8 bf[8];
#pragma unroll
                        for (int ks = 0; ks < 8; ++ks) { f4 u0 = (f4){0.f, 0.f, 0.f, 0.f}, u1 = u0;
#pragma unroll
                            for (int i = 0; i < 4; ++i) { u0 += *(const f4*)(p0 + (size_t)i * 8 * SZ_PARTW + (2 * ks) * 1024 + ln * 16) * mi[i]; u1 += *(const f4*)(p0 + (size_t)i * 8 * SZ_PARTW + (2 * ks + 1) * 1024 + ln * 16) * mi[i]; }
                            bf[ks] = pack8(u0 * inv, u1 * inv); }
                        const h16* wuvt = WSP(h16, W_WOS + lq * SZ_WOS) + (size_t)head * 64 * 256;
                        h16* dst = cats + (size_t)(b * 32 + tq) * 1024 + 256 + head * 64 + 4 * g4;
#pragma unroll
                        for (int dt = 0; dt < 4; ++dt) { f4 od = (f4){0.f, 0.f, 0.f, 0.f};
#pragma unroll
                            for (int ks = 0; ks < 8; ++ks) { const h16* wp = wuvt + (size_t)(16 * dt + fr) * 256 + 32 * ks + 4 * g4;
                                od = __builtin_amdgcn_mfma_f32_16x16x32_f16(cat44(*(const h4*)wp, *(const h4*)(wp + 16)), bf[ks], od, 0, 0, 0); }
                            *(h4*)(dst + 16 * dt) = pack4(od); }
                        asm volatile("s_waitcnt vmcnt(0)" ::: "memory"); __syncthreads();
                        if (tix == 0) { __builtin_amdgcn_fence(__ATOMIC_RELEASE, "agent"); asm volatile("s_waitcnt vmcnt(0)" ::: "memory"); (void)xb_add(sdone, 1u); }
                    }
                } else if (item < N_SA + N_PA) {
                    constexpr int KS = 208, VS = 144, KBUF = 64 * KS, VBUF = 64 * VS;
                    const h16* qb = WSP(h16, W_Q); const h16* kb = WSP(h16, W_K); const h16* vb = WSP(h16, W_V); h16* cat = WSP(h16, W_CAT);
                    const int it = item - N_SA, qblk = 7 - (it >> 7), bh = it & 127, b = bh >> 3, head = bh & 7;
                    const int r0 = qblk * 256 + 32 * wave, ntw = (r0 >> 6) + 1, ntb = 4 * (qblk + 1);
                    h8 qf[2][3];
#pragma unroll
                    for (int qs = 0; qs < 2; ++qs)
#pragma unroll
                        for (int ks = 0; ks < 3; ++ks) qf[qs][ks] = *(const h8*)(qb + (size_t)(b * SEQ + r0 + 16 * qs + fr) * QW + head * 96 + 32 * ks + 8 * g4);
                    f4 o[2][4]; float mrow[2] = {-1e30f, -1e30f}, lrow[2] = {0.f, 0.f};
#pragma unroll
                    for (int qs = 0; qs < 2; ++qs)
#pragma unroll
                        for (int ct = 0; ct < 4; ++ct) o[qs][ct] = (f4){0.f, 0.f, 0.f, 0.f};
                    const int k0key = tix / 12, k0part = tix % 12, k1key = (tix + 512) / 12, k1part = (tix + 512) % 12, vkey = tix >> 3, vpart = tix & 7;
                    const h16* kg0 = kb + (size_t)b * SEQ * KW + head * 96 + (size_t)k0key * KW + k0part * 8; const h16* kg1 = kb + (size_t)b * SEQ * KW + head * 96 + (size_t)k1key * KW + k1part * 8;
                    const h16* vg = vb + (size_t)b * SEQ * VW + head * 64 + (size_t)vkey * VW + vpart * 8;
                    const int lk0 = k0key * KS + k0part * 16, lk1 = k1key * KS + k1part * 16, lv = 2 * KBUF + vkey * VS + vpart * 16;
                    h8 pk0, pk1 = (h8){0, 0, 0, 0, 0, 0, 0, 0}, pv;
                    pk0 = *(const h8*)kg0; if (tix < 256) pk1 = *(const h8*)kg1; pv = *(const h8*)vg;
                    *(LAS h8*)(lds + lk0) = pk0; if (tix < 256) *(LAS h8*)(lds + lk1) = pk1; *(LAS h8*)(lds + lv) = pv;
                    __syncthreads();
                    for (int t = 0; t < ntb; ++t) {
                        const int co = (t & 1), no = ((t + 1) & 1);
                        if (t + 1 < ntb) { const size_t ro = (size_t)(t + 1) * 64;
                            pk0 = *(const h8*)(kg0 + ro * KW); if (tix < 256) pk1 = *(const h8*)(kg1 + ro * KW); pv = *(const h8*)(vg + ro * VW); }
                        if (t < ntw) attn_tile<3, 4, 2, KS, VS>(lds + co * KBUF, lds + 2 * KBUF + co * VBUF, qf, o, mrow, lrow, 4, ln);
                        if (t + 1 < ntb) { *(LAS h8*)(lds + no * KBUF + lk0) = pk0; if (tix < 256) *(LAS h8*)(lds + no * KBUF + lk1) = pk1; *(LAS h8*)(lds + no * VBUF + lv) = pv; }
                        __syncthreads();
                    }
#pragma unroll
                    for (int qs = 0; qs < 2; ++qs) { float lt = lrow[qs]; lt += shx(lt, 16, ln); lt += shx(lt, 32, ln); const float inv = 1.f / lt;
                        h16* dst = cat + (size_t)(b * SEQ + r0 + 16 * qs + fr) * 1024 + 256 + head * 64 + 4 * g4;
#pragma unroll
                        for (int ct = 0; ct < 4; ++ct) *(h4*)(dst + 16 * ct) = pack4(o[qs][ct] * inv); }
                } else if (item < N_SA + N_PA + N_PS) {
                    const float* abuf = WSP(float, W_A); const float* bbuf = WSP(float, W_B); const h16* z = WSP(h16, W_Z); h16* cat = WSP(h16, W_CAT);
                    const int it = item - N_SA - N_PA, b = it >> 3, ch = (it & 7) * 32 + (ln & 31), seg = wave * 2 + (ln >> 5), tl = seg * 32 + (ln & 31);
                    const size_t rbase = (size_t)b * SEQ + seg * 128;
                    float A = 1.f, B = 0.f;
#pragma unroll 16
                    for (int i = 0; i < 128; ++i) { const float a = abuf[(rbase + i) * 256 + ch], bb = bbuf[(rbase + i) * 256 + ch]; B = a * B + bb; A *= a; }
                    LAS float* sA = (LAS float*)lds; LAS float* sB = sA + 512;
                    sA[tl] = A; sB[tl] = B;
                    __syncthreads();
                    float h = 0.f;
                    for (int s2 = 0; s2 < seg; ++s2) h = sA[s2 * 32 + (ln & 31)] * h + sB[s2 * 32 + (ln & 31)];
#pragma unroll 16
                    for (int i = 0; i < 128; ++i) { const float a = abuf[(rbase + i) * 256 + ch], bb = bbuf[(rbase + i) * 256 + ch]; h = a * h + bb;
                        const float gt = (float)z[(rbase + i) * ZW + 1440 + ch]; cat[(rbase + i) * 1024 + 768 + ch] = (h16)(h * gt); }
                    if (seg == 15) out[O_PH + ((size_t)lq * NB + b) * 256 + ch] = h;
                } else {
                    const float* abuf = WSP(float, W_A); const float* bbuf = WSP(float, W_B); const h16* z = WSP(h16, W_Z); h16* cats = WSP(h16, W_CATS);
                    const int it = item - N_SA - N_PA - N_PS, idx = it * 512 + tix, b = idx >> 8, ch = idx & 255;
                    float h = kp->in[4][((size_t)lq * DBATCH + b) * 256 + ch];
                    for (int t = 0; t < DSEQ; ++t) { const size_t r = (size_t)MP + b * 32 + t; h = abuf[r * 256 + ch] * h + bbuf[r * 256 + ch];
                        const float gt = (float)z[r * ZW + 1440 + ch]; cats[(size_t)(b * 32 + t) * 1024 + 768 + ch] = (h16)(h * gt); }
                    out[O_SH + ((size_t)lq * DBATCH + b) * 256 + ch] = h;
                    asm volatile("s_waitcnt vmcnt(0)" ::: "memory"); __syncthreads();
                    if (tix == 0) { __builtin_amdgcn_fence(__ATOMIC_RELEASE, "agent"); asm volatile("s_waitcnt vmcnt(0)" ::: "memory"); (void)xb_add(sdone, 1u); }
                }
            }
        }
        GSYNC();

        for (int rep = 0; rep < NREP(9); ++rep) if (PHM & (1u << 9)) { PH_BEGIN
          conv_gate_items((unsigned)((MP / 4) * (DFF / 8)) + (unsigned)gtid, (unsigned)((MT / 4) * (DFF / 8)), (unsigned)NGT, 4, WSP(h16, W_UP), WSP(h16, W_ACT),
                          kp->in[28] + (size_t)lq * 3 * DFF2, kp->in[29] + (size_t)lq * DFF2, kp->in[6] + (size_t)lq * DBATCH * 2 * DFF2);
          const int lp = lq > 0 ? lq - 1 : 0;
          Gemm g{WSP(h16, W_CAT), WSP(h16, W_WO + lq * SZ_WO), MP, 1024, 1024, 1024, 1024}; StaticOrder S; S.init(MP, 1024, G, bid);
          EpiRes E{WSP(h16, W_XH), WSP(float, W_STATS + (size_t)(lp * 2 + 1) * SZ_STATS), kp->in[9] + lp * DM, kp->in[10] + lp * DM, lq > 0, WSP(float, W_STATS + (size_t)(lq * 2) * SZ_STATS)}; gemm_phase(lds, g, S, E, tid); }
        GSYNC();

        for (int rep = 0; rep < NREP(12); ++rep) if (PHM & (1u << 12)) { PH_BEGIN
          Gemm g{WSP(h16, W_XH), WSP(h16, W_WUP + lq * SZ_WUP), MP, DFF2, 1024, 1024, 1024}; StaticOrder S; S.init(MP, DFF2, G, bid);
          EpiUp E{WSP(h16, W_UP), out + O_PFC + (size_t)lq * NB * 2 * DFF2, (O_SFC + (size_t)lq * DBATCH * 2 * DFF2) - (O_PFC + (size_t)lq * NB * 2 * DFF2), WSP(float, W_STATS + (size_t)(lq * 2) * SZ_STATS), WSP(float, W_CD + lq * SZ_CD) + 2 * ZW, WSP(float, W_CD + lq * SZ_CD) + 2 * ZW + DFF2, 0}; gemm_phase(lds, g, S, E, tid); }
        GSYNC();

        for (int rep = 0; rep < NREP(13); ++rep) if (PHM & (1u << 13)) { PH_BEGIN
            if (bid < 16) { const size_t ro = (size_t)(MP / BM + (bid >> 2)) * BM;
                Gemm g{WSP(h16, W_ACT) + ro * DFF, WSP(h16, W_WDN + lq * SZ_WDN), BM, 1024, DFF, DFF, DFF}; StaticOrder S; S.init(BM, 1024, 4, bid & 3);
                EpiRes E{WSP(h16, W_XH) + ro * DM, WSP(float, W_STATS + (size_t)(lq * 2) * SZ_STATS) + 2 * ro, kp->in[7] + lq * DM, kp->in[8] + lq * DM, true, WSP(float, W_STATS + (size_t)(lq * 2 + 1) * SZ_STATS) + 2 * ro}; gemm_phase(lds, g, S, E, tid); }
            else conv_gate_items((unsigned)(gtid - 16 * 512), (unsigned)((DFF / 8) * (MP / 32)), (unsigned)(NGT - 16 * 512), 32, WSP(h16, W_UP), WSP(h16, W_ACT),
                                 kp->in[28] + (size_t)lq * 3 * DFF2, kp->in[29] + (size_t)lq * DFF2, kp->in[6] + (size_t)lq * DBATCH * 2 * DFF2); }
        GSYNC();

        for (int rep = 0; rep < NREP(14); ++rep) if (PHM & (1u << 14)) { PH_BEGIN
          Gemm g{WSP(h16, W_ACT), WSP(h16, W_WDN + lq * SZ_WDN), MP, 1024, DFF, DFF, DFF}; StaticOrder S; S.init(MP, 1024, G, bid); EpiRes E{WSP(h16, W_XH), WSP(float, W_STATS + (size_t)(lq * 2) * SZ_STATS), kp->in[7] + lq * DM, kp->in[8] + lq * DM, true, WSP(float, W_STATS + (size_t)(lq * 2 + 1) * SZ_STATS)}; gemm_phase(lds, g, S, E, tid); }
        GSYNC();

    }
    { const int l = DEPTH - 1; PH_BEGIN
        const float* gg = kp->in[9] + lq * DM; const float* bb = kp->in[10] + lq * DM; const h16* pre2 = WSP(h16, W_XH); const float* st = WSP(float, W_STATS + (size_t)(lq * 2 + 1) * SZ_STATS);
        for (size_t i = gtid; i < (size_t)MT * (DM / 4); i += NGT) { const int row = (int)(i >> 8), c = (int)(i & 255) * 4;
            const float sm = st[2 * row], sq = st[2 * row + 1], mean = sm * (1.f / DM), rstd = rsqrtf(sq * (1.f / DM) - mean * mean + 1e-5f);
            const h4 xv = *(const h4*)(pre2 + (size_t)row * DM + c);
            *(f4*)(out + O_Y + (size_t)row * DM + c) = ((f4){(float)xv[0], (float)xv[1], (float)xv[2], (float)xv[3]} - mean) * rstd * *(const f4*)(gg + c) + *(const f4*)(bb + c); }
    }
}

extern "C" void kernel_launch(void* const* d_in, const int* in_sizes, int n_in, void* d_out, int out_size, void* d_ws, size_t ws_size, hipStream_t stream) {
    constexpr size_t kDynLds = STAGE_BYTES;
    static int grid_blocks = 0;
    if (!grid_blocks) {
        if (n_in != 31 || (size_t)out_size != O_END || ws_size < W_END) { fprintf(stderr, "kernel_launch: unexpected shapes n_in %d out %d ws %zu (need %zu)\n", n_in, out_size, ws_size, (size_t)W_END); grid_blocks = -1; return; }
        int dev = 0, cus = 0, per_cu = 0;
        hipGetDevice(&dev);
        hipDeviceGetAttribute(&cus, hipDeviceAttributeMultiprocessorCount, dev);
        hipFuncSetAttribute((const void*)trunk_fwd, hipFuncAttributeMaxDynamicSharedMemorySize, (int)kDynLds);
        hipOccupancyMaxActiveBlocksPerMultiprocessor(&per_cu, (const void*)trunk_fwd, 512, kDynLds);
        if (per_cu < 1) per_cu = 1;
        grid_blocks = cus * per_cu;
        if (grid_blocks > 256) grid_blocks = 256;
        if (grid_blocks < 32) { fprintf(stderr, "kernel_launch: grid %d too small\n", grid_blocks); grid_blocks = -1; return; }
    }
    if (grid_blocks < 0) return;
    hipMemsetAsync((char*)d_ws + W_CTR, 0, W_ZERO_END, stream);
    Params p{};
    for (int i = 0; i < 31; ++i) p.in[i] = (const float*)d_in[i];
    p.out = (float*)d_out; p.ws = (unsigned char*)d_ws;
    void* args[] = {&p};
    hipError_t e = hipLaunchCooperativeKernel((const void*)trunk_fwd, dim3(grid_blocks), dim3(512), args, kDynLds, stream);
    if (e != hipSuccess) fprintf(stderr, "cooperative launch failed: %s (grid %d)\n", hipGetErrorString(e), grid_blocks);
}
```

Measured before the change: 6.501 ms.

## Move up-proj LN folding into conv-gate, batch loads in scans and epilogues

The up-projection GEMM epilogue now stores raw accumulators with nontemporal stores. The LayerNorm affine correction (mean/rstd, c/d vectors) and the conv-state output are recomputed in the conv-gate pass, which also batches its row loads four at a time. Several other loops are restructured to issue loads ahead of the dependent arithmetic: the MLA-norm/rotary/conv phase, the RG-LRU scans (16-deep register batches), and the final LayerNorm. The cost is that the normalisation of the two halo rows is recomputed per segment, and register pressure rises.

Result: faster. 6.161 ms (-5.2%).

```diff
diff --git a/kernel.hip b/kernel.hip
--- a/kernel.hip
+++ b/kernel.hip
@@ -346,26 +346,13 @@
 };
 struct EpiUp {
     static constexpr bool PERM = true;
-    h16* up; float* pfc; size_t sdelta; const float* st; const float* cv; const float* dv; int rowoff;
+    h16* up; int rowoff;
     DEVI void operator()(const Acc& acc, const Unit& u, int wr, int wc, int fr, int fq) const {
         const int rowb = rowoff + u.pm * BM + wr * 64 + fr, colb = u.pn * BM + wc * 32 + fq * 8;
-        float mean[8], rstd[8]; f4 c[2][2], d[2][2];
-#pragma unroll
-        for (int r = 0; r < 8; ++r) { const int row = ROW_OF(r); const float sm = st[2 * row], sq = st[2 * row + 1]; mean[r] = sm * (1.f / DM); rstd[r] = rsqrtf(sq * (1.f / DM) - mean[r] * mean[r] + 1e-5f); }
-#pragma unroll
-        for (int bj = 0; bj < 2; ++bj)
-#pragma unroll
-            for (int n = 0; n < 2; ++n) { c[bj][n] = *(const f4*)(cv + colb + bj * HALF + 4 * n); d[bj][n] = *(const f4*)(dv + colb + bj * HALF + 4 * n); }
-#pragma unroll
-        for (int r = 0; r < 8; ++r) { const int row = ROW_OF(r);
-            bool has_st; size_t so;
-            if (row < MP) { const int t = row & (SEQ - 1); has_st = t >= SEQ - 2; so = ((size_t)(row >> 11) * 2 + (t - (SEQ - 2))) * DFF2; }
-            else { const int rs = row - MP, t = rs & 31; has_st = t >= DSEQ - 2; so = sdelta + ((size_t)(rs >> 5) * 2 + (t - (DSEQ - 2))) * DFF2; }
-#pragma unroll
-            for (int bj = 0; bj < 2; ++bj) { const int col = colb + bj * HALF;
-                const f4 v0 = (acc[r >> 2][bj][r & 3][0] - c[bj][0] * mean[r]) * rstd[r] + d[bj][0], v1 = (acc[r >> 2][bj][r & 3][1] - c[bj][1] * mean[r]) * rstd[r] + d[bj][1];
-                *(h8*)(up + (size_t)row * DFF2 + col) = pack8(v0, v1);
-                if (has_st) { float* sp = pfc + so + col; *(f4*)sp = v0; *(f4*)(sp + 4) = v1; } } }
+#pragma unroll
+        for (int r = 0; r < 8; ++r) { h16* p = up + (size_t)ROW_OF(r) * DFF2 + colb;
+#pragma unroll
+            for (int bj = 0; bj < 2; ++bj) __builtin_nontemporal_store(pack8(acc[r >> 2][bj][r & 3][0], acc[r >> 2][bj][r & 3][1]), (h8*)(p + bj * HALF)); }
     }
 };
 
@@ -448,39 +435,47 @@
 }
 
 
-DEVI void conv_gate_items(unsigned it_begin, unsigned it_end, unsigned it_step, const int rseg, const h16* up, h16* act, const float* fw, const float* fb, const float* stf) {
+struct ConvP { const h16* up; h16* act; const float* fw; const float* fb; const float* stf; const float* st; const float* cv; const float* dv; float* pfc; size_t sdelta; };
+DEVI void conv_gate_items(unsigned it_begin, unsigned it_end, unsigned it_step, const int rseg, const ConvP P) {
     constexpr int NCG = DFF / 8;
     for (unsigned it = it_begin; it < it_end; it += it_step) { const int seg = (int)(it / (unsigned)NCG), cg = (int)(it - (unsigned)seg * NCG), j0 = cg * 8, row0 = seg * rseg;
-        const bool samp = row0 >= MP; const int t0 = samp ? ((row0 - MP) & 31) : (row0 & (SEQ - 1)), bb = (row0 - MP) >> 5;
-        const f4 bg0 = *(const f4*)(fb + j0), bg1 = *(const f4*)(fb + j0 + 4), bv0 = *(const f4*)(fb + DFF + j0), bv1 = *(const f4*)(fb + DFF + j0 + 4);
+        const bool samp = row0 >= MP; const int t0 = samp ? ((row0 - MP) & 31) : (row0 & (SEQ - 1)), bb = (row0 - MP) >> 5, T = samp ? DSEQ : SEQ;
+        const f4 bg0 = *(const f4*)(P.fb + j0), bg1 = *(const f4*)(P.fb + j0 + 4), bv0 = *(const f4*)(P.fb + DFF + j0), bv1 = *(const f4*)(P.fb + DFF + j0 + 4);
+        const f4 cg0_ = *(const f4*)(P.cv + j0), cg1_ = *(const f4*)(P.cv + j0 + 4), cv0_ = *(const f4*)(P.cv + DFF + j0), cv1_ = *(const f4*)(P.cv + DFF + j0 + 4);
+        const f4 dg0_ = *(const f4*)(P.dv + j0), dg1_ = *(const f4*)(P.dv + j0 + 4), dv0_ = *(const f4*)(P.dv + DFF + j0), dv1_ = *(const f4*)(P.dv + DFF + j0 + 4);
         f4 wg0[3], wg1[3], wv0[3], wv1[3];
 #pragma unroll
-        for (int j = 0; j < 3; ++j) { const float* wj = fw + (size_t)j * DFF2; wg0[j] = *(const f4*)(wj + j0); wg1[j] = *(const f4*)(wj + j0 + 4); wv0[j] = *(const f4*)(wj + DFF + j0); wv1[j] = *(const f4*)(wj + DFF + j0 + 4); }
+        for (int j = 0; j < 3; ++j) { const float* wj = P.fw + (size_t)j * DFF2; wg0[j] = *(const f4*)(wj + j0); wg1[j] = *(const f4*)(wj + j0 + 4); wv0[j] = *(const f4*)(wj + DFF + j0); wv1[j] = *(const f4*)(wj + DFF + j0 + 4); }
+#define CG_LOADROW(row, G0, G1, V0, V1) do { const h16* _u = P.up + (size_t)(row) * DFF2 + j0; const h8 _a = *(const h8*)_u, _c = *(const h8*)(_u + DFF); \
+            const float _sm = P.st[2 * (row)], _sq = P.st[2 * (row) + 1], _mean = _sm * (1.f / DM), _rstd = __builtin_amdgcn_rsqf(_sq * (1.f / DM) - _mean * _mean + 1e-5f); \
+            G0 = ((f4){(float)_a[0], (float)_a[1], (float)_a[2], (float)_a[3]} - cg0_ * _mean) * _rstd + dg0_; G1 = ((f4){(float)_a[4], (float)_a[5], (float)_a[6], (float)_a[7]} - cg1_ * _mean) * _rstd + dg1_; \
+            V0 = ((f4){(float)_c[0], (float)_c[1], (float)_c[2], (float)_c[3]} - cv0_ * _mean) * _rstd + dv0_; V1 = ((f4){(float)_c[4], (float)_c[5], (float)_c[6], (float)_c[7]} - cv1_ * _mean) * _rstd + dv1_; } while (0)
         f4 ag0, ag1, av0, av1, bg0_, bg1_, bv0_, bv1_;
-        if (t0 > 0) { const h16* u2 = up + (size_t)(row0 - 2) * DFF2; const h16* u1 = u2 + DFF2;
-            const h8 a = *(const h8*)(u2 + j0), c = *(const h8*)(u2 + DFF + j0), d = *(const h8*)(u1 + j0), e = *(const h8*)(u1 + DFF + j0);
-            ag0 = (f4){(float)a[0], (float)a[1], (float)a[2], (float)a[3]}; ag1 = (f4){(float)a[4], (float)a[5], (float)a[6], (float)a[7]};
-            av0 = (f4){(float)c[0], (float)c[1], (float)c[2], (float)c[3]}; av1 = (f4){(float)c[4], (float)c[5], (float)c[6], (float)c[7]};
-            bg0_ = (f4){(float)d[0], (float)d[1], (float)d[2], (float)d[3]}; bg1_ = (f4){(float)d[4], (float)d[5], (float)d[6], (float)d[7]};
-            bv0_ = (f4){(float)e[0], (float)e[1], (float)e[2], (float)e[3]}; bv1_ = (f4){(float)e[4], (float)e[5], (float)e[6], (float)e[7]}; }
-        else if (samp) { const float* s2 = stf + (size_t)bb * 2 * DFF2; const float* s1 = s2 + DFF2;
+        if (t0 > 0) { CG_LOADROW(row0 - 2, ag0, ag1, av0, av1); CG_LOADROW(row0 - 1, bg0_, bg1_, bv0_, bv1_); }
+        else if (samp) { const float* s2 = P.stf + (size_t)bb * 2 * DFF2; const float* s1 = s2 + DFF2;
             ag0 = *(const f4*)(s2 + j0); ag1 = *(const f4*)(s2 + j0 + 4); av0 = *(const f4*)(s2 + DFF + j0); av1 = *(const f4*)(s2 + DFF + j0 + 4);
             bg0_ = *(const f4*)(s1 + j0); bg1_ = *(const f4*)(s1 + j0 + 4); bv0_ = *(const f4*)(s1 + DFF + j0); bv1_ = *(const f4*)(s1 + DFF + j0 + 4); }
         else { ag0 = ag1 = av0 = av1 = bg0_ = bg1_ = bv0_ = bv1_ = (f4){0.f, 0.f, 0.f, 0.f}; }
-        const h16* ur = up + (size_t)row0 * DFF2 + j0; h16* ar = act + (size_t)row0 * DFF + j0;
-#pragma unroll 4
-        for (int r = 0; r < rseg; ++r) { const h8 a = *(const h8*)(ur + (size_t)r * DFF2), c = *(const h8*)(ur + (size_t)r * DFF2 + DFF);
-            const f4 cg0 = (f4){(float)a[0], (float)a[1], (float)a[2], (float)a[3]}, cg1 = (f4){(float)a[4], (float)a[5], (float)a[6], (float)a[7]};
-            const f4 cv0 = (f4){(float)c[0], (float)c[1], (float)c[2], (float)c[3]}, cv1 = (f4){(float)c[4], (float)c[5], (float)c[6], (float)c[7]};
-            const f4 g0 = bg0 + ag0 * wg0[0] + bg0_ * wg0[1] + cg0 * wg0[2], g1 = bg1 + ag1 * wg1[0] + bg1_ * wg1[1] + cg1 * wg1[2];
-            const f4 v0 = bv0 + av0 * wv0[0] + bv0_ * wv0[1] + cv0 * wv0[2], v1 = bv1 + av1 * wv1[0] + bv1_ * wv1[1] + cv1 * wv1[2];
-            h8 o;
-#pragma unroll
-            for (int e = 0; e < 4; ++e) { o[e] = (h16)(gelu_f(g0[e]) * v0[e]); o[4 + e] = (h16)(gelu_f(g1[e]) * v1[e]); }
-            *(h8*)(ar + (size_t)r * DFF) = o;
-            ag0 = bg0_; ag1 = bg1_; av0 = bv0_; av1 = bv1_; bg0_ = cg0; bg1_ = cg1; bv0_ = cv0; bv1_ = cv1; } }
-}
-
+        h16* ar = P.act + (size_t)row0 * DFF + j0;
+        for (int r0 = 0; r0 < rseg; r0 += 4) { h8 ra[4], rc[4]; float rsm[4], rsq[4];
+#pragma unroll
+            for (int k = 0; k < 4; ++k) { const int row = row0 + r0 + k; const h16* u_ = P.up + (size_t)row * DFF2 + j0; ra[k] = *(const h8*)u_; rc[k] = *(const h8*)(u_ + DFF); rsm[k] = P.st[2 * row]; rsq[k] = P.st[2 * row + 1]; }
+#pragma unroll
+            for (int k = 0; k < 4; ++k) { const int r = r0 + k; const float mean = rsm[k] * (1.f / DM), rstd = __builtin_amdgcn_rsqf(rsq[k] * (1.f / DM) - mean * mean + 1e-5f);
+                const f4 cg0 = ((f4){(float)ra[k][0], (float)ra[k][1], (float)ra[k][2], (float)ra[k][3]} - cg0_ * mean) * rstd + dg0_, cg1 = ((f4){(float)ra[k][4], (float)ra[k][5], (float)ra[k][6], (float)ra[k][7]} - cg1_ * mean) * rstd + dg1_;
+                const f4 cv0 = ((f4){(float)rc[k][0], (float)rc[k][1], (float)rc[k][2], (float)rc[k][3]} - cv0_ * mean) * rstd + dv0_, cv1 = ((f4){(float)rc[k][4], (float)rc[k][5], (float)rc[k][6], (float)rc[k][7]} - cv1_ * mean) * rstd + dv1_;
+                const f4 g0 = bg0 + ag0 * wg0[0] + bg0_ * wg0[1] + cg0 * wg0[2], g1 = bg1 + ag1 * wg1[0] + bg1_ * wg1[1] + cg1 * wg1[2];
+                const f4 v0 = bv0 + av0 * wv0[0] + bv0_ * wv0[1] + cv0 * wv0[2], v1 = bv1 + av1 * wv1[0] + bv1_ * wv1[1] + cv1 * wv1[2];
+                h8 o;
+#pragma unroll
+                for (int e = 0; e < 4; ++e) { o[e] = (h16)(gelu_f(g0[e]) * v0[e]); o[4 + e] = (h16)(gelu_f(g1[e]) * v1[e]); }
+                __builtin_nontemporal_store(o, (h8*)(ar + (size_t)r * DFF));
+                const int t = t0 + r;
+                if (t >= T - 2) { float* so = P.pfc + (samp ? P.sdelta + ((size_t)bb * 2 + (t - (T - 2))) * DFF2 : ((size_t)(row0 >> 11) * 2 + (t - (T - 2))) * DFF2) + j0;
+                    *(f4*)so = cg0; *(f4*)(so + 4) = cg1; *(f4*)(so + DFF) = cv0; *(f4*)(so + DFF + 4) = cv1; }
+                ag0 = bg0_; ag1 = bg1_; av0 = bv0_; av1 = bv1_; bg0_ = cg0; bg1_ = cg1; bv0_ = cv0; bv1_ = cv1; } } }
+#undef CG_LOADROW
+}
 
 #define XB_TMO      128
 #define XB_XCNT(j)  (256  + 64 * (j))
@@ -611,39 +606,47 @@
         for (int rep = 0; rep < NREP(2); ++rep) if (PHM & (1u << 2)) { PH_BEGIN
             const float* qn_g = kp->in[15] + lq * 384; const float* kvn_g = kp->in[17] + lq * 256;
             const float* cw = kp->in[20] + (size_t)lq * 4 * 256; const float* cb = kp->in[21] + lq * 256; const float* stc = kp->in[5] + (size_t)lq * DBATCH * 3 * 256;
-            const h16* z = WSP(h16, W_Z); h16* cqn = WSP(h16, W_CQN); h16* ckvn = WSP(h16, W_CKVN); h16* knew = WSP(h16, W_KNEW); h16* kb = WSP(h16, W_K); h16* xc = WSP(h16, W_XC);
-            const float* ropec = WSP(float, W_ROPE); const float* ropes = ropec + NPOS * 16;
+            const h16* __restrict__ z = WSP(h16, W_Z); h16* __restrict__ cqn = WSP(h16, W_CQN); h16* __restrict__ ckvn = WSP(h16, W_CKVN); h16* __restrict__ knew = WSP(h16, W_KNEW); h16* __restrict__ kb = WSP(h16, W_K); h16* __restrict__ xc = WSP(h16, W_XC);
+            const float* __restrict__ ropec = WSP(float, W_ROPE); const float* __restrict__ ropes = ropec + NPOS * 16;
             for (int row = gw; row < MT; row += NGW) {
                 const h16* zr = z + (size_t)row * ZW; const bool samp = row >= MP; const int rs = row - MP;
-                const int t = samp ? (rs & 31) : (row & (SEQ - 1)), bb = samp ? (rs >> 5) : (row >> 11);
-                { float v[6]; float ss = 0.f;
-#pragma unroll
-                    for (int i = 0; i < 3; ++i) { const h2 x = *(const h2*)(zr + 512 + 2 * lane + 128 * i); v[2 * i] = (float)x[0]; v[2 * i + 1] = (float)x[1]; ss += v[2 * i] * v[2 * i] + v[2 * i + 1] * v[2 * i + 1]; }
-                    const float rr = rsqrtf(wave_sum(ss, lane) * (1.f / 384.f) + 1e-6f);
-#pragma unroll
-                    for (int i = 0; i < 3; ++i) { const int c = 2 * lane + 128 * i; h2 o; o[0] = (h16)(v[2 * i] * rr * qn_g[c]); o[1] = (h16)(v[2 * i + 1] * rr * qn_g[c + 1]); *(h2*)(cqn + (size_t)row * 384 + c) = o; } }
-                { const h4 x = *(const h4*)(zr + 896 + 4 * lane); f4 v; float ss = 0.f;
-#pragma unroll
-                    for (int e = 0; e < 4; ++e) { v[e] = (float)x[e]; ss += v[e] * v[e]; }
-                    const float rr = rsqrtf(wave_sum(ss, lane) * (1.f / 256.f) + 1e-6f); const f4 gg = *(const f4*)(kvn_g + 4 * lane); v = v * rr * gg;
-                    if (!samp) { *(f4*)(out + O_PLAT + ((size_t)lq * MP + row) * 256 + 4 * lane) = v; *(h4*)(ckvn + (size_t)row * 256 + 4 * lane) = pack4(v); }
-                    else { *(f4*)(out + O_SLAT + ((size_t)lq * MS + rs) * 256 + 4 * lane) = v; *(h4*)(knew + (size_t)rs * KNW + 4 * lane) = pack4(v); } }
-                if (lane < 16) { const int pidx = samp ? SEQ + t : t; const float c = ropec[pidx * 16 + lane], s = ropes[pidx * 16 + lane];
-                    const float x1 = (float)zr[1152 + lane], x2 = (float)zr[1168 + lane], o1 = x1 * c - x2 * s, o2 = x1 * s + x2 * c;
+                const int t = samp ? (rs & 31) : (row & (SEQ - 1)), bb = samp ? (rs >> 5) : (row >> 11), T = samp ? DSEQ : SEQ;
+                h2 xq[3];
+#pragma unroll
+                for (int i = 0; i < 3; ++i) xq[i] = *(const h2*)(zr + 512 + 2 * lane + 128 * i);
+                const h4 xkv = *(const h4*)(zr + 896 + 4 * lane);
+                const int pidx = samp ? SEQ + t : t, l16 = lane & 15;
+                const float rc = ropec[pidx * 16 + l16], rsn = ropes[pidx * 16 + l16], kx1 = (float)zr[1152 + l16], kx2 = (float)zr[1168 + l16];
+                const int c = 4 * lane; f4 xl[4];
+#pragma unroll
+                for (int j = 0; j < 4; ++j) { const int tau = t - 3 + j;
+                    if (tau >= 0) { const h4 x = *(const h4*)(zr - (ptrdiff_t)(3 - j) * ZW + 1184 + c); xl[j] = (f4){(float)x[0], (float)x[1], (float)x[2], (float)x[3]}; }
+                    else if (samp) xl[j] = *(const f4*)(stc + ((size_t)bb * 3 + (3 + tau)) * 256 + c);
+                    else xl[j] = (f4){0.f, 0.f, 0.f, 0.f}; }
+                float vq[6], ssq = 0.f, sskv = 0.f; f4 vkv;
+#pragma unroll
+                for (int i = 0; i < 3; ++i) { vq[2 * i] = (float)xq[i][0]; vq[2 * i + 1] = (float)xq[i][1]; ssq += vq[2 * i] * vq[2 * i] + vq[2 * i + 1] * vq[2 * i + 1]; }
+#pragma unroll
+                for (int e = 0; e < 4; ++e) { vkv[e] = (float)xkv[e]; sskv += vkv[e] * vkv[e]; }
+#pragma unroll
+                for (int o = 1; o < 64; o <<= 1) { ssq += shx(ssq, o, lane); sskv += shx(sskv, o, lane); }
+                { const float rr = rsqrtf(ssq * (1.f / 384.f) + 1e-6f);
+#pragma unroll
+                  for (int i = 0; i < 3; ++i) { const int cc = 2 * lane + 128 * i; h2 o; o[0] = (h16)(vq[2 * i] * rr * qn_g[cc]); o[1] = (h16)(vq[2 * i + 1] * rr * qn_g[cc + 1]); *(h2*)(cqn + (size_t)row * 384 + cc) = o; } }
+                { const float rr = rsqrtf(sskv * (1.f / 256.f) + 1e-6f); const f4 v = vkv * rr * *(const f4*)(kvn_g + 4 * lane);
+                  if (!samp) { *(f4*)(out + O_PLAT + ((size_t)lq * MP + row) * 256 + 4 * lane) = v; *(h4*)(ckvn + (size_t)row * 256 + 4 * lane) = pack4(v); }
+                  else { *(f4*)(out + O_SLAT + ((size_t)lq * MS + rs) * 256 + 4 * lane) = v; *(h4*)(knew + (size_t)rs * KNW + 4 * lane) = pack4(v); } }
+                if (lane < 16) { const float o1 = kx1 * rc - kx2 * rsn, o2 = kx1 * rsn + kx2 * rc;
                     if (!samp) { float* o = out + O_PKR + ((size_t)lq * MP + row) * 32; o[lane] = o1; o[16 + lane] = o2;
                         h16* kr = kb + (size_t)row * KW + 64;
 #pragma unroll
                         for (int hh = 0; hh < 8; ++hh) { kr[hh * 96 + lane] = (h16)o1; kr[hh * 96 + 16 + lane] = (h16)o2; } }
                     else { float* o = out + O_SKR + ((size_t)lq * MS + rs) * 32; o[lane] = o1; o[16 + lane] = o2; knew[(size_t)rs * KNW + 256 + lane] = (h16)o1; knew[(size_t)rs * KNW + 272 + lane] = (h16)o2; } }
-                { const int c = 4 * lane; f4 accv = *(const f4*)(cb + c);
-#pragma unroll
-                    for (int j = 0; j < 4; ++j) { const int tau = t - 3 + j; f4 xv;
-                        if (tau >= 0) { const h4 x = *(const h4*)(zr - (ptrdiff_t)(3 - j) * ZW + 1184 + c); xv = (f4){(float)x[0], (float)x[1], (float)x[2], (float)x[3]}; }
-                        else if (samp) xv = *(const f4*)(stc + ((size_t)bb * 3 + (3 + tau)) * 256 + c);
-                        else xv = (f4){0.f, 0.f, 0.f, 0.f};
-                        accv += xv * *(const f4*)(cw + j * 256 + c);
-                        if (j == 3) { const int T = samp ? DSEQ : SEQ; if (t >= T - 3) { float* o = samp ? out + O_SLC + (((size_t)lq * DBATCH + bb) * 3 + (t - (T - 3))) * 256 : out + O_PLC + (((size_t)lq * NB + bb) * 3 + (t - (T - 3))) * 256; *(f4*)(o + c) = xv; } } }
-                    *(h4*)(xc + (size_t)row * 256 + c) = pack4(accv); }
+                { f4 accv = *(const f4*)(cb + c);
+#pragma unroll
+                  for (int j = 0; j < 4; ++j) accv += xl[j] * *(const f4*)(cw + j * 256 + c);
+                  if (t >= T - 3) { float* o = samp ? out + O_SLC + (((size_t)lq * DBATCH + bb) * 3 + (t - (T - 3))) * 256 : out + O_PLC + (((size_t)lq * NB + bb) * 3 + (t - (T - 3))) * 256; *(f4*)(o + c) = xl[3]; }
+                  *(h4*)(xc + (size_t)row * 256 + c) = pack4(accv); }
             }
         }
         GSYNC();
@@ -683,11 +686,15 @@
 #pragma unroll
                         for (int ct = 0; ct < 4; ++ct) { const h4 lo = trrd(lds + (32 * ks + 8 * g4 + q_) * 144 + (16 * ct + 4 * p_) * 2), hi = trrd(lds + (32 * ks + 8 * g4 + 4 + q_) * 144 + (16 * ct + 4 * p_) * 2);
                             sacc[ct] = __builtin_amdgcn_mfma_f32_16x16x32_f16(wf, cat44(lo, hi), sacc[ct], 0, 0, 0); } }
-#pragma unroll
-                    for (int jx = 0; jx < 4; ++jx) { const int ii = i0 + 4 * g4 + jx; const float bs = gb_s[head * 128 + ii]; const size_t r = (size_t)R0 + ii;
-#pragma unroll
-                        for (int ct = 0; ct < 4; ++ct) { const int d = head * 64 + 16 * ct + fr; const float uval = (float)z[r * ZW + d]; const h16 o = (h16)(uval * (sacc[ct][jx] + bs));
-                            cat[r * 1024 + d] = o; } }
+                    float uval[4][4], bsv[4];
+#pragma unroll
+                    for (int jx = 0; jx < 4; ++jx) { const int ii = i0 + 4 * g4 + jx; bsv[jx] = gb_s[head * 128 + ii];
+#pragma unroll
+                        for (int ct = 0; ct < 4; ++ct) uval[jx][ct] = (float)z[((size_t)R0 + ii) * ZW + head * 64 + 16 * ct + fr]; }
+#pragma unroll
+                    for (int jx = 0; jx < 4; ++jx) { const size_t r = (size_t)R0 + i0 + 4 * g4 + jx;
+#pragma unroll
+                        for (int ct = 0; ct < 4; ++ct) cat[r * 1024 + head * 64 + 16 * ct + fr] = (h16)(uval[jx][ct] * (sacc[ct][jx] + bsv[jx])); }
                 }
             }
             __syncthreads();
@@ -716,7 +723,7 @@
                     __syncthreads();
                     const int ro = (MP / BM + pnl) * BM;
                     Gemm g{WSP(h16, W_XH) + (size_t)ro * DM, WSP(h16, W_WUP + lq * SZ_WUP), BM, DFF2, 1024, 1024, 1024}; StaticOrder S; S.init(BM, DFF2, 22, pnc);
-                    EpiUp E{WSP(h16, W_UP), out + O_PFC + (size_t)lq * NB * 2 * DFF2, (O_SFC + (size_t)lq * DBATCH * 2 * DFF2) - (O_PFC + (size_t)lq * NB * 2 * DFF2), WSP(float, W_STATS + (size_t)(lq * 2) * SZ_STATS), WSP(float, W_CD + lq * SZ_CD) + 2 * ZW, WSP(float, W_CD + lq * SZ_CD) + 2 * ZW + DFF2, ro};
+                    EpiUp E{WSP(h16, W_UP), ro};
                     gemm_phase(lds, g, S, E, tix);
                 } else if (item < 0) {
                     if (tix == 0) { unsigned sp = 0; while (xb_ld(sdone) < 80u) { __builtin_amdgcn_s_sleep(4); if (++sp > (1u << 22)) break; }
@@ -863,16 +870,21 @@
                     __syncthreads();
                     float h = 0.f;
                     for (int s2 = 0; s2 < seg; ++s2) h = sA[s2 * 32 + (ln & 31)] * h + sB[s2 * 32 + (ln & 31)];
-#pragma unroll 16
-                    for (int i = 0; i < 128; ++i) { const float a = abuf[(rbase + i) * 256 + ch], bb = bbuf[(rbase + i) * 256 + ch]; h = a * h + bb;
-                        const float gt = (float)z[(rbase + i) * ZW + 1440 + ch]; cat[(rbase + i) * 1024 + 768 + ch] = (h16)(h * gt); }
+                    for (int i0 = 0; i0 < 128; i0 += 16) { float av[16], bv[16], gv[16];
+#pragma unroll
+                        for (int k = 0; k < 16; ++k) { av[k] = abuf[(rbase + i0 + k) * 256 + ch]; bv[k] = bbuf[(rbase + i0 + k) * 256 + ch]; gv[k] = (float)z[(rbase + i0 + k) * ZW + 1440 + ch]; }
+#pragma unroll
+                        for (int k = 0; k < 16; ++k) { h = av[k] * h + bv[k]; cat[(rbase + i0 + k) * 1024 + 768 + ch] = (h16)(h * gv[k]); } }
                     if (seg == 15) out[O_PH + ((size_t)lq * NB + b) * 256 + ch] = h;
                 } else {
                     const float* abuf = WSP(float, W_A); const float* bbuf = WSP(float, W_B); const h16* z = WSP(h16, W_Z); h16* cats = WSP(h16, W_CATS);
                     const int it = item - N_SA - N_PA - N_PS, idx = it * 512 + tix, b = idx >> 8, ch = idx & 255;
                     float h = kp->in[4][((size_t)lq * DBATCH + b) * 256 + ch];
-                    for (int t = 0; t < DSEQ; ++t) { const size_t r = (size_t)MP + b * 32 + t; h = abuf[r * 256 + ch] * h + bbuf[r * 256 + ch];
-                        const float gt = (float)z[r * ZW + 1440 + ch]; cats[(size_t)(b * 32 + t) * 1024 + 768 + ch] = (h16)(h * gt); }
+                    for (int t0 = 0; t0 < DSEQ; t0 += 16) { float av[16], bv[16], gv[16];
+#pragma unroll
+                        for (int k = 0; k < 16; ++k) { const size_t r = (size_t)MP + b * 32 + t0 + k; av[k] = abuf[r * 256 + ch]; bv[k] = bbuf[r * 256 + ch]; gv[k] = (float)z[r * ZW + 1440 + ch]; }
+#pragma unroll
+                        for (int k = 0; k < 16; ++k) { h = av[k] * h + bv[k]; cats[(size_t)(b * 32 + t0 + k) * 1024 + 768 + ch] = (h16)(h * gv[k]); } }
                     out[O_SH + ((size_t)lq * DBATCH + b) * 256 + ch] = h;
                     asm volatile("s_waitcnt vmcnt(0)" ::: "memory"); __syncthreads();
                     if (tix == 0) { __builtin_amdgcn_fence(__ATOMIC_RELEASE, "agent"); asm volatile("s_waitcnt vmcnt(0)" ::: "memory"); (void)xb_add(sdone, 1u); }
@@ -882,8 +894,7 @@
         GSYNC();
 
         for (int rep = 0; rep < NREP(9); ++rep) if (PHM & (1u << 9)) { PH_BEGIN
-          conv_gate_items((unsigned)((MP / 4) * (DFF / 8)) + (unsigned)gtid, (unsigned)((MT / 4) * (DFF / 8)), (unsigned)NGT, 4, WSP(h16, W_UP), WSP(h16, W_ACT),
-                          kp->in[28] + (size_t)lq * 3 * DFF2, kp->in[29] + (size_t)lq * DFF2, kp->in[6] + (size_t)lq * DBATCH * 2 * DFF2);
+          conv_gate_items((unsigned)((MP / 4) * (DFF / 8)) + (unsigned)gtid, (unsigned)((MT / 4) * (DFF / 8)), (unsigned)NGT, 4, ConvP{WSP(h16, W_UP), WSP(h16, W_ACT), kp->in[28] + (size_t)lq * 3 * DFF2, kp->in[29] + (size_t)lq * DFF2, kp->in[6] + (size_t)lq * DBATCH * 2 * DFF2, WSP(float, W_STATS + (size_t)(lq * 2) * SZ_STATS), WSP(float, W_CD + lq * SZ_CD) + 2 * ZW, WSP(float, W_CD + lq * SZ_CD) + 2 * ZW + DFF2, out + O_PFC + (size_t)lq * NB * 2 * DFF2, (O_SFC + (size_t)lq * DBATCH * 2 * DFF2) - (O_PFC + (size_t)lq * NB * 2 * DFF2)});
           const int lp = lq > 0 ? lq - 1 : 0;
           Gemm g{WSP(h16, W_CAT), WSP(h16, W_WO + lq * SZ_WO), MP, 1024, 1024, 1024, 1024}; StaticOrder S; S.init(MP, 1024, G, bid);
           EpiRes E{WSP(h16, W_XH), WSP(float, W_STATS + (size_t)(lp * 2 + 1) * SZ_STATS), kp->in[9] + lp * DM, kp->in[10] + lp * DM, lq > 0, WSP(float, W_STATS + (size_t)(lq * 2) * SZ_STATS)}; gemm_phase(lds, g, S, E, tid); }
@@ -891,15 +902,14 @@
 
         for (int rep = 0; rep < NREP(12); ++rep) if (PHM & (1u << 12)) { PH_BEGIN
           Gemm g{WSP(h16, W_XH), WSP(h16, W_WUP + lq * SZ_WUP), MP, DFF2, 1024, 1024, 1024}; StaticOrder S; S.init(MP, DFF2, G, bid);
-          EpiUp E{WSP(h16, W_UP), out + O_PFC + (size_t)lq * NB * 2 * DFF2, (O_SFC + (size_t)lq * DBATCH * 2 * DFF2) - (O_PFC + (size_t)lq * NB * 2 * DFF2), WSP(float, W_STATS + (size_t)(lq * 2) * SZ_STATS), WSP(float, W_CD + lq * SZ_CD) + 2 * ZW, WSP(float, W_CD + lq * SZ_CD) + 2 * ZW + DFF2, 0}; gemm_phase(lds, g, S, E, tid); }
+          EpiUp E{WSP(h16, W_UP), 0}; gemm_phase(lds, g, S, E, tid); }
         GSYNC();
 
         for (int rep = 0; rep < NREP(13); ++rep) if (PHM & (1u << 13)) { PH_BEGIN
             if (bid < 16) { const size_t ro = (size_t)(MP / BM + (bid >> 2)) * BM;
                 Gemm g{WSP(h16, W_ACT) + ro * DFF, WSP(h16, W_WDN + lq * SZ_WDN), BM, 1024, DFF, DFF, DFF}; StaticOrder S; S.init(BM, 1024, 4, bid & 3);
                 EpiRes E{WSP(h16, W_XH) + ro * DM, WSP(float, W_STATS + (size_t)(lq * 2) * SZ_STATS) + 2 * ro, kp->in[7] + lq * DM, kp->in[8] + lq * DM, true, WSP(float, W_STATS + (size_t)(lq * 2 + 1) * SZ_STATS) + 2 * ro}; gemm_phase(lds, g, S, E, tid); }
-            else conv_gate_items((unsigned)(gtid - 16 * 512), (unsigned)((DFF / 8) * (MP / 32)), (unsigned)(NGT - 16 * 512), 32, WSP(h16, W_UP), WSP(h16, W_ACT),
-                                 kp->in[28] + (size_t)lq * 3 * DFF2, kp->in[29] + (size_t)lq * DFF2, kp->in[6] + (size_t)lq * DBATCH * 2 * DFF2); }
+            else conv_gate_items((unsigned)(gtid - 16 * 512), (unsigned)((DFF / 8) * (MP / 32)), (unsigned)(NGT - 16 * 512), 32, ConvP{WSP(h16, W_UP), WSP(h16, W_ACT), kp->in[28] + (size_t)lq * 3 * DFF2, kp->in[29] + (size_t)lq * DFF2, kp->in[6] + (size_t)lq * DBATCH * 2 * DFF2, WSP(float, W_STATS + (size_t)(lq * 2) * SZ_STATS), WSP(float, W_CD + lq * SZ_CD) + 2 * ZW, WSP(float, W_CD + lq * SZ_CD) + 2 * ZW + DFF2, out + O_PFC + (size_t)lq * NB * 2 * DFF2, (O_SFC + (size_t)lq * DBATCH * 2 * DFF2) - (O_PFC + (size_t)lq * NB * 2 * DFF2)}); }
         GSYNC();
 
         for (int rep = 0; rep < NREP(14); ++rep) if (PHM & (1u << 14)) { PH_BEGIN
@@ -909,10 +919,13 @@
     }
     { const int l = DEPTH - 1; PH_BEGIN
         const float* gg = kp->in[9] + lq * DM; const float* bb = kp->in[10] + lq * DM; const h16* pre2 = WSP(h16, W_XH); const float* st = WSP(float, W_STATS + (size_t)(lq * 2 + 1) * SZ_STATS);
-        for (size_t i = gtid; i < (size_t)MT * (DM / 4); i += NGT) { const int row = (int)(i >> 8), c = (int)(i & 255) * 4;
-            const float sm = st[2 * row], sq = st[2 * row + 1], mean = sm * (1.f / DM), rstd = rsqrtf(sq * (1.f / DM) - mean * mean + 1e-5f);
-            const h4 xv = *(const h4*)(pre2 + (size_t)row * DM + c);
-            *(f4*)(out + O_Y + (size_t)row * DM + c) = ((f4){(float)xv[0], (float)xv[1], (float)xv[2], (float)xv[3]} - mean) * rstd * *(const f4*)(gg + c) + *(const f4*)(bb + c); }
+        for (size_t i0 = gtid; i0 < (size_t)MT * (DM / 4); i0 += 4 * NGT) { h4 xv[4]; float sm[4], sq[4];
+#pragma unroll
+            for (int u = 0; u < 4; ++u) { const size_t i = i0 + u * NGT; if (i < (size_t)MT * (DM / 4)) { const int row = (int)(i >> 8), c = (int)(i & 255) * 4; xv[u] = *(const h4*)(pre2 + (size_t)row * DM + c); sm[u] = st[2 * row]; sq[u] = st[2 * row + 1]; } }
+#pragma unroll
+            for (int u = 0; u < 4; ++u) { const size_t i = i0 + u * NGT; if (i < (size_t)MT * (DM / 4)) { const int row = (int)(i >> 8), c = (int)(i & 255) * 4;
+                const float mean = sm[u] * (1.f / DM), rstd = rsqrtf(sq[u] * (1.f / DM) - mean * mean + 1e-5f);
+                *(f4*)(out + O_Y + (size_t)row * DM + c) = ((f4){(float)xv[u][0], (float)xv[u][1], (float)xv[u][2], (float)xv[u][3]} - mean) * rstd * *(const f4*)(gg + c) + *(const f4*)(bb + c); } } }
     }
 }
 
```
